# Kernel optimization log

Measured on AMD Instinct MI355X. Metric: run time of the kernel, lower is better.

Reference implementation:

```python
"""Hybrid interleaved diffusion backbone: 4 layers over latent tokens with a context prefix.

Layer i uses token mixer (i mod 2): 0 = windowed grouped-query attention with per-head sink
logits and 2-D axial rotary (latent queries also read all context keys in the same softmax);
1 = order-2 Hyena gated long convolution (bidirectional implicit filters applied via FFT,
context and latent as separate sequences). Every layer is followed by a PEER product-key
expert-retrieval channel mixer. adaLN (shift, scale, gate) from SiLU(c) for latent tokens
and from SiLU(c_ctx) for context tokens, through the same per-layer linear map.

Inputs: x (BATCH, SEQ, D_MODEL), c (BATCH, D_MODEL), ctx (BATCH, CTX_LEN, D_MODEL),
c_ctx (D_MODEL,), plus per-layer parameters. Output: (BATCH, SEQ, D_MODEL).
"""
import math
import jax, jax.numpy as jnp
from jax import lax

D_MODEL = 2048
BATCH = 8
SEQ = 2048
DEPTH = 4

GRID_W = 64
CTX_LEN = 256
N_MIXERS = 2
N_MODS = 6
RMS_EPS = 1e-6
NEG_INF = -1e30
HEAD_DIM = 128
N_Q_HEADS = D_MODEL // HEAD_DIM
N_KV_HEADS = 4
GQA_GROUP = N_Q_HEADS // N_KV_HEADS
WINDOW = 128
ATTN_BLOCK = 128
ROPE_BASE = 10000.0
HY_ORDER = 2
HY_SHORT_W = 3
HY_EMB_BANDS = 16
HY_EMB_DIM = 1 + 2 * HY_EMB_BANDS
HY_FILTER_HIDDEN = 64
HY_INNER_MLPS = 2
HY_MOD_SHIFT = 0.05
HY_N_DIR = 2
PEER_HEADS = 8
PEER_N_KEYS = 128
PEER_N_EXPERTS = PEER_N_KEYS * PEER_N_KEYS
PEER_D_KEY = 256
PEER_HALF = PEER_D_KEY // 2
PEER_TOPK = 16
PEER_CHUNK = 128

N_ATTN_LAYERS = (DEPTH + N_MIXERS - 1) // N_MIXERS
N_HYENA_LAYERS = DEPTH // N_MIXERS


def rms_norm(x, g):
    xf = x.astype(jnp.float32)
    y = xf * lax.rsqrt(jnp.mean(xf * xf, axis=-1, keepdims=True) + RMS_EPS)
    return (y * g.astype(jnp.float32)).astype(x.dtype)


def modulate(h, g, shift, scale):
    return rms_norm(h, g) * (1 + scale) + shift


def axial_rope_tables(seq_len):
    rows = seq_len // GRID_W
    row = jnp.repeat(jnp.arange(rows), GRID_W).astype(jnp.float32)
    col = jnp.tile(jnp.arange(GRID_W), rows).astype(jnp.float32)
    n_freq = HEAD_DIM // 4
    inv = ROPE_BASE ** (-jnp.arange(n_freq, dtype=jnp.float32) / n_freq)
    ar, ac = row[:, None] * inv, col[:, None] * inv
    ang = jnp.concatenate([ar, ar, ac, ac], axis=-1)
    return jnp.cos(ang), jnp.sin(ang)


def apply_rope(x, cos, sin):
    x1, x2, x3, x4 = jnp.split(x, 4, axis=-1)
    rot = jnp.concatenate([-x2, x1, -x4, x3], axis=-1)
    out = x.astype(jnp.float32) * cos[:, None, :] + rot.astype(jnp.float32) * sin[:, None, :]
    return out.astype(x.dtype)


def sink_softmax(s, sink):
    m = jnp.maximum(jnp.max(s, axis=-1, keepdims=True), sink)
    p = jnp.exp(s - m)
    return p / (jnp.sum(p, axis=-1, keepdims=True) + jnp.exp(sink - m))


def windowed_gqa_with_sink(h_lat, h_ctx, w_qkv, w_o, sink, with_ctx_queries):
    B, L, _ = h_lat.shape
    C = h_ctx.shape[1]
    nb = L // ATTN_BLOCK
    qd, kvd = N_Q_HEADS * HEAD_DIM, N_KV_HEADS * HEAD_DIM
    scale = HEAD_DIM ** -0.5
    sink = sink.astype(jnp.float32).reshape(N_KV_HEADS, GQA_GROUP, 1, 1)

    q_l, k_l, v_l = jnp.split(h_lat @ w_qkv, [qd, qd + kvd], axis=-1)
    cos, sin = axial_rope_tables(L)
    q_l = apply_rope(q_l.reshape(B, L, N_Q_HEADS, HEAD_DIM), cos, sin)
    k_l = apply_rope(k_l.reshape(B, L, N_KV_HEADS, HEAD_DIM), cos, sin)
    v_l = v_l.reshape(B, L, N_KV_HEADS, HEAD_DIM)

    k_c, v_c = jnp.split(h_ctx @ w_qkv[:, qd:], 2, axis=-1)
    k_c = k_c.reshape(B, C, N_KV_HEADS, HEAD_DIM)
    v_c = v_c.reshape(B, C, N_KV_HEADS, HEAD_DIM)

    qb = q_l.reshape(B, nb, ATTN_BLOCK, N_KV_HEADS, GQA_GROUP, HEAD_DIM)

    def band(t):
        tp = jnp.pad(t, ((0, 0), (ATTN_BLOCK, ATTN_BLOCK), (0, 0), (0, 0)))
        tp = tp.reshape(B, nb + 2, ATTN_BLOCK, N_KV_HEADS, HEAD_DIM)
        return jnp.concatenate([tp[:, :-2], tp[:, 1:-1], tp[:, 2:]], axis=2)

    kw, vw = band(k_l), band(v_l)
    s_win = jnp.einsum('bnqhgd,bnkhd->bnhgqk', qb, kw, preferred_element_type=jnp.float32) * scale
    a = jnp.arange(ATTN_BLOCK)[:, None]
    kb = jnp.arange(3 * ATTN_BLOCK)[None, :]
    near = jnp.abs(kb - a - ATTN_BLOCK) <= WINDOW
    kpos = (jnp.arange(nb)[:, None, None] - 1) * ATTN_BLOCK + kb[None]
    valid = near[None] & (kpos >= 0) & (kpos < L)
    s_win = jnp.where(valid[None, :, None, None], s_win, NEG_INF)
    s_ctx = jnp.einsum('bnqhgd,bkhd->bnhgqk', qb, k_c, preferred_element_type=jnp.float32) * scale

    p = sink_softmax(jnp.concatenate([s_win, s_ctx], axis=-1), sink).astype(v_l.dtype)
    p_win, p_ctx = p[..., :3 * ATTN_BLOCK], p[..., 3 * ATTN_BLOCK:]
    o = (jnp.einsum('bnhgqk,bnkhd->bnqhgd', p_win, vw)
         + jnp.einsum('bnhgqk,bkhd->bnqhgd', p_ctx, v_c))
    y_lat = o.reshape(B, L, qd) @ w_o

    y_ctx = None
    if with_ctx_queries:
        q_c = (h_ctx @ w_qkv[:, :qd]).reshape(B, C, N_KV_HEADS, GQA_GROUP, HEAD_DIM)
        s_cc = jnp.einsum('bqhgd,bkhd->bhgqk', q_c, k_c, preferred_element_type=jnp.float32) * scale
        p_cc = sink_softmax(s_cc, sink).astype(v_c.dtype)
        y_ctx = jnp.einsum('bhgqk,bkhd->bqhgd', p_cc, v_c).reshape(B, C, qd) @ w_o
    return y_lat, y_ctx


def centred_short_conv(x, w, b):
    L = x.shape[1]
    r = HY_SHORT_W // 2
    xp = jnp.pad(x, ((0, 0), (r, r), (0, 0)))
    out = b
    for j in range(HY_SHORT_W):
        out = out + xp[:, j:j + L] * w[j]
    return out


def hyena_filter_spectra(L, f_w1, f_b1, f_w2, f_b2, f_w3, decay):
    f32 = jnp.float32
    t = jnp.arange(L, dtype=f32)
    t01 = t / L
    bands = jnp.arange(1, HY_EMB_BANDS + 1, dtype=f32)
    ang = 2.0 * math.pi * t[:, None] * bands[None, :] / L
    z = jnp.concatenate([t01[:, None], jnp.cos(ang), jnp.sin(ang)], axis=-1)
    h = jnp.sin(z @ f_w1.astype(f32) + f_b1.astype(f32))
    for i in range(HY_INNER_MLPS):
        h = jnp.sin(h @ f_w2[i].astype(f32) + f_b2[i].astype(f32))
    h = (h @ f_w3.astype(f32)).reshape(L, HY_ORDER, HY_N_DIR, D_MODEL)
    window = jnp.exp(-t01[:, None, None] * jnp.abs(decay.astype(f32))[None]) + HY_MOD_SHIFT
    h = h * window[:, :, None, :]
    fwd, bwd = h[:, :, 0], h[:, :, 1]
    filt2l = jnp.concatenate([fwd, jnp.zeros((1, HY_ORDER, D_MODEL), f32), bwd[1:][::-1]], axis=0)
    return jnp.fft.rfft(filt2l, axis=0)


def long_conv(z, spec, bias):
    L = z.shape[1]
    zf = z.astype(jnp.float32)
    y = jnp.fft.irfft(jnp.fft.rfft(zf, n=2 * L, axis=1) * spec[None], n=2 * L, axis=1)[:, :L]
    return (y + zf * bias.astype(jnp.float32)).astype(z.dtype)


def hyena_sequence(h, w_in, conv_w, conv_b, f_w1, f_b1, f_w2, f_b2, f_w3, decay, fbias, w_out):
    L = h.shape[1]
    u = centred_short_conv(h @ w_in, conv_w, conv_b)
    v, x1, x2 = jnp.split(u, 3, axis=-1)
    spec = hyena_filter_spectra(L, f_w1, f_b1, f_w2, f_b2, f_w3, decay)
    z = x1 * long_conv(v, spec[:, 0], fbias[0])
    y = x2 * long_conv(z, spec[:, 1], fbias[1])
    return y @ w_out


def peer_ffn(h, w_q, keys1, keys2, u_tab, v_tab):
    B, L, D = h.shape
    chunks = h.reshape((B * L) // PEER_CHUNK, PEER_CHUNK, D)

    def one_chunk(xc):
        q = (xc @ w_q).reshape(PEER_CHUNK, PEER_HEADS, PEER_D_KEY)
        q1, q2 = q[..., :PEER_HALF], q[..., PEER_HALF:]
        s1 = jnp.einsum('chd,hkd->chk', q1, keys1, preferred_element_type=jnp.float32)
        s2 = jnp.einsum('chd,hkd->chk', q2, keys2, preferred_element_type=jnp.float32)
        v1, i1 = lax.top_k(s1, PEER_TOPK)
        v2, i2 = lax.top_k(s2, PEER_TOPK)
        cand_s = (v1[..., :, None] + v2[..., None, :]).reshape(PEER_CHUNK, PEER_HEADS, PEER_TOPK * PEER_TOPK)
        cand_i = (i1[..., :, None] * PEER_N_KEYS + i2[..., None, :]).reshape(PEER_CHUNK, PEER_HEADS, PEER_TOPK * PEER_TOPK)
        top_s, pos = lax.top_k(cand_s, PEER_TOPK)
        idx = jnp.take_along_axis(cand_i, pos, axis=-1)
        g = jax.nn.softmax(top_s, axis=-1)
        u = jnp.take(u_tab, idx, axis=0)
        act = jax.nn.gelu(jnp.einsum('chkd,cd->chk', u, xc, preferred_element_type=jnp.float32), approximate=False)
        v = jnp.take(v_tab, idx, axis=0)
        return jnp.einsum('chk,chkd->cd', (g * act).astype(xc.dtype), v)

    return lax.map(one_chunk, chunks).reshape(B, L, D)


def setup_inputs(seed: int = 0) -> dict:
    key = jax.random.key(seed)
    ks = jax.random.split(key, 32)
    f32 = jnp.float32
    D = D_MODEL
    qkv_w = N_Q_HEADS * HEAD_DIM + 2 * N_KV_HEADS * HEAD_DIM

    def nrm(k, shape, s):
        return jax.random.normal(k, shape, f32) * s

    decay_base = jnp.abs(jnp.linspace(math.log(1e-2) / 0.3, math.log(1e-2) / 1.5, D, dtype=f32))
    return {
        "x": nrm(ks[0], (BATCH, SEQ, D), 1.0),
        "c": nrm(ks[1], (BATCH, D), 1.0),
        "ctx": nrm(ks[2], (BATCH, CTX_LEN, D), 1.0),
        "c_ctx": nrm(ks[3], (D,), 1.0),
        "ada_w": nrm(ks[4], (DEPTH, D, N_MODS * D), 0.5 * D ** -0.5),
        "ada_b": nrm(ks[5], (DEPTH, N_MODS * D), 0.02),
        "norm_mix_g": 1.0 + nrm(ks[6], (DEPTH, D), 0.02),
        "norm_ffn_g": 1.0 + nrm(ks[7], (DEPTH, D), 0.02),
        "final_g": 1.0 + nrm(ks[8], (D,), 0.02),
        "attn_w_qkv": nrm(ks[9], (N_ATTN_LAYERS, D, qkv_w), D ** -0.5),
        "attn_w_o": nrm(ks[10], (N_ATTN_LAYERS, N_Q_HEADS * HEAD_DIM, D), (N_Q_HEADS * HEAD_DIM) ** -0.5),
        "attn_sink": nrm(ks[11], (N_ATTN_LAYERS, N_Q_HEADS), 1.0),
        "hy_w_in": nrm(ks[12], (N_HYENA_LAYERS, D, 3 * D), D ** -0.5),
        "hy_conv_w": nrm(ks[13], (N_HYENA_LAYERS, HY_SHORT_W, 3 * D), HY_SHORT_W ** -0.5),
        "hy_conv_b": nrm(ks[14], (N_HYENA_LAYERS, 3 * D), 0.02),
        "hy_f_w1": nrm(ks[15], (N_HYENA_LAYERS, HY_EMB_DIM, HY_FILTER_HIDDEN), HY_EMB_DIM ** -0.5),
        "hy_f_b1": nrm(ks[16], (N_HYENA_LAYERS, HY_FILTER_HIDDEN), 0.1),
        "hy_f_w2": nrm(ks[17], (N_HYENA_LAYERS, HY_INNER_MLPS, HY_FILTER_HIDDEN, HY_FILTER_HIDDEN), HY_FILTER_HIDDEN ** -0.5),
        "hy_f_b2": nrm(ks[18], (N_HYENA_LAYERS, HY_INNER_MLPS, HY_FILTER_HIDDEN), 0.1),
        "hy_f_w3": nrm(ks[19], (N_HYENA_LAYERS, HY_FILTER_HIDDEN, HY_ORDER * HY_N_DIR * D), 0.01),
        "hy_decay": decay_base[None, None, :] * (1.0 + nrm(ks[20], (N_HYENA_LAYERS, HY_ORDER, D), 0.05)),
        "hy_fbias": nrm(ks[21], (N_HYENA_LAYERS, HY_ORDER, D), 0.1),
        "hy_w_out": nrm(ks[22], (N_HYENA_LAYERS, D, D), D ** -0.5),
        "peer_w_q": nrm(ks[23], (DEPTH, D, PEER_HEADS * PEER_D_KEY), D ** -0.5),
        "peer_keys1": nrm(ks[24], (DEPTH, PEER_HEADS, PEER_N_KEYS, PEER_HALF), PEER_HALF ** -0.5),
        "peer_keys2": nrm(ks[25], (DEPTH, PEER_HEADS, PEER_N_KEYS, PEER_HALF), PEER_HALF ** -0.5),
        "peer_u": nrm(ks[26], (DEPTH, PEER_N_EXPERTS, D), D ** -0.5),
        "peer_v": nrm(ks[27], (DEPTH, PEER_N_EXPERTS, D), 0.25),
    }


def reference(x, c, ctx, c_ctx, ada_w, ada_b, norm_mix_g, norm_ffn_g, final_g,
              attn_w_qkv, attn_w_o, attn_sink,
              hy_w_in, hy_conv_w, hy_conv_b, hy_f_w1, hy_f_b1, hy_f_w2, hy_f_b2, hy_f_w3,
              hy_decay, hy_fbias, hy_w_out,
              peer_w_q, peer_keys1, peer_keys2, peer_u, peer_v):
    D = D_MODEL
    last_attn = max(i for i in range(DEPTH) if i % N_MIXERS == 0)
    cond_lat = jax.nn.silu(c)[:, None, :]
    cond_ctx = jax.nn.silu(c_ctx)[None, None, :]
    h_lat, h_ctx = x, ctx
    for i in range(DEPTH):
        is_attn = (i % N_MIXERS) == 0
        j = i // N_MIXERS
        ctx_update = i < last_attn
        sh1, sc1, g1, sh2, sc2, g2 = jnp.split(cond_lat @ ada_w[i] + ada_b[i], N_MODS, axis=-1)
        a_lat = modulate(h_lat, norm_mix_g[i], sh1, sc1)
        if ctx_update:
            csh1, csc1, cg1, csh2, csc2, cg2 = jnp.split(cond_ctx @ ada_w[i] + ada_b[i], N_MODS, axis=-1)
        else:
            csh1, csc1 = jnp.split(cond_ctx @ ada_w[i][:, :2 * D] + ada_b[i][:2 * D], 2, axis=-1)

        if is_attn:
            a_ctx = modulate(h_ctx, norm_mix_g[i], csh1, csc1)
            y_lat, y_ctx = windowed_gqa_with_sink(a_lat, a_ctx, attn_w_qkv[j], attn_w_o[j],
                                                  attn_sink[j], ctx_update)
        else:
            hy_args = (hy_w_in[j], hy_conv_w[j], hy_conv_b[j], hy_f_w1[j], hy_f_b1[j], hy_f_w2[j],
                       hy_f_b2[j], hy_f_w3[j], hy_decay[j], hy_fbias[j], hy_w_out[j])
            y_lat = hyena_sequence(a_lat, *hy_args)
            y_ctx = None
            if ctx_update:
                a_ctx = modulate(h_ctx, norm_mix_g[i], csh1, csc1)
                y_ctx = hyena_sequence(a_ctx, *hy_args)

        peer_args = (peer_w_q[i], peer_keys1[i], peer_keys2[i], peer_u[i], peer_v[i])
        h_lat = h_lat + g1 * y_lat
        h_lat = h_lat + g2 * peer_ffn(modulate(h_lat, norm_ffn_g[i], sh2, sc2), *peer_args)
        if ctx_update:
            h_ctx = h_ctx + cg1 * y_ctx
            h_ctx = h_ctx + cg2 * peer_ffn(modulate(h_ctx, norm_ffn_g[i], csh2, csc2), *peer_args)
    return rms_norm(h_lat, final_g)
```

## Files before the change

### kernel.hip

```cpp
#include <hip/hip_runtime.h>
#include <stdint.h>
#include <stdio.h>

typedef unsigned short bf16_t;
typedef short bf16x8 __attribute__((ext_vector_type(8)));
typedef float f32x4 __attribute__((ext_vector_type(4)));
typedef unsigned u32x4 __attribute__((ext_vector_type(4)));
typedef unsigned u32x2 __attribute__((ext_vector_type(2)));

#define DI __device__ __forceinline__

constexpr int DM = 2048;
constexpr int NB = 8;
constexpr int SEQ = 2048;
constexpr int CTX = 256;
constexpr int T_LAT = NB * SEQ;
constexpr int T_CTX = NB * CTX;
constexpr int T_ALL = T_LAT + T_CTX;
constexpr int NMOD = 6;
constexpr int HD = 128, NQH = 16, NKVH = 4;
constexpr int QKVW = 3072;
constexpr int PH = 8, PNK = 128, PTOPK = 16;
constexpr int NEXP = 16384;

DI bf16_t f2bf(float f) { unsigned u = __float_as_uint(f); u += 0x7fffu + ((u >> 16) & 1u); return (bf16_t)(u >> 16); }
DI float bf2f(bf16_t b) { return __uint_as_float(((unsigned)b) << 16); }
DI float wave_sum(float v) { for (int o = 32; o >= 1; o >>= 1) v += __shfl_xor(v, o); return v; }
DI float wave_max(float v) { for (int o = 32; o >= 1; o >>= 1) v = fmaxf(v, __shfl_xor(v, o)); return v; }

__host__ __device__ inline int head_perm(int p) { const int G = p >> 5, half = (p >> 4) & 1, j = p & 15; const int base = (G & 1) * 16 + (G >> 1) * 64; return base + j + 32 * half; }

struct WS {
    size_t bar, cond, ada, rope, h, a, q, k, vt, o, ut, yt, idx, gate, wqkv, wo, win, wout, wq, filt, filtc, h3, pu, pv, end;
};
static WS make_ws() {
    WS w; size_t p = 0;
    auto take = [&](size_t bytes) { size_t r = p; p += (bytes + 255) & ~(size_t)255; return r; };
    w.bar = take(64 * 1024);
    w.cond = take((size_t)9 * DM * 4);
    w.ada = take((size_t)4 * 9 * NMOD * DM * 4);
    w.rope = take((size_t)64 * 32 * 8);
    w.h = take((size_t)T_ALL * DM * 4);
    w.a = take((size_t)T_ALL * DM * 2);
    w.q = take((size_t)T_ALL * DM * 2);
    w.k = take((size_t)T_ALL * 512 * 2);
    w.vt = take((size_t)512 * T_ALL * 2);
    w.o = take((size_t)T_ALL * DM * 2);
    w.ut = take((size_t)3 * DM * T_ALL * 2);
    w.yt = take((size_t)DM * T_ALL * 2);
    w.idx = take((size_t)T_ALL * 128 * 4);
    w.gate = take((size_t)T_ALL * 128 * 4);
    w.wqkv = take((size_t)2 * QKVW * DM * 2);
    w.wo = take((size_t)2 * DM * DM * 2);
    w.win = take((size_t)2 * 3 * DM * DM * 2);
    w.wout = take((size_t)2 * DM * DM * 2);
    w.wq = take((size_t)4 * DM * DM * 2);
    w.filt = take((size_t)2 * 2 * DM * 4096 * 2);
    w.filtc = take((size_t)2 * DM * 512 * 2);
    w.h3 = take((size_t)2 * (SEQ + CTX) * 64 * 4);
    w.pu = take((size_t)NEXP * DM * 2);
    w.pv = take((size_t)NEXP * DM * 2);
    w.end = p;
    return w;
}

__global__ void k_cond(const float* __restrict__ c, const float* __restrict__ c_ctx, float* __restrict__ cond) {
    const int i = blockIdx.x * 256 + threadIdx.x;
    if (i < 9 * DM) { const float v = i < 8 * DM ? c[i] : c_ctx[i - 8 * DM]; cond[i] = v / (1.0f + expf(-v)); }
}
__global__ void k_ada(const float* __restrict__ cond, const float* __restrict__ ada_w, const float* __restrict__ ada_b, float* __restrict__ ada) {
    const int gid = blockIdx.x * 256 + threadIdx.x;
    const int i = gid / (NMOD * DM), n = gid % (NMOD * DM);
    float acc[9];
#pragma unroll
    for (int b = 0; b < 9; ++b) acc[b] = 0.f;
    const float* w = ada_w + (size_t)i * DM * NMOD * DM + n;
    for (int k = 0; k < DM; ++k) {
        const float wv = w[(size_t)k * NMOD * DM];
#pragma unroll
        for (int b = 0; b < 9; ++b) acc[b] += cond[b * DM + k] * wv;
    }
    const float bb = ada_b[i * NMOD * DM + n];
#pragma unroll
    for (int b = 0; b < 9; ++b) ada[((size_t)i * 9 + b) * NMOD * DM + n] = acc[b] + bb;
}
__global__ void k_wt(const float* __restrict__ W, bf16_t* __restrict__ Wt, int K, int N, int nperm) {
    __shared__ float tile[64][65];
    const int n0 = blockIdx.x * 64, k0 = blockIdx.y * 64, tx = threadIdx.x & 63, ty = threadIdx.x >> 6;
    const int n = n0 + tx; const int src = n < nperm ? (n & ~127) + head_perm(n & 127) : n;
    for (int kk = ty; kk < 64; kk += 4) tile[kk][tx] = W[(size_t)(k0 + kk) * N + src];
    __syncthreads();
    for (int nn = ty; nn < 64; nn += 4) Wt[(size_t)(n0 + nn) * K + k0 + tx] = f2bf(tile[tx][nn]);
}
__global__ void k_rope(float2* __restrict__ rope) {
    const int i = blockIdx.x * 256 + threadIdx.x; if (i >= 64 * 32) return;
    const int pos = i >> 5, f = i & 31; const float inv = powf(10000.0f, -(float)f / 32.0f); const float ang = (float)pos * inv;
    rope[i] = make_float2(cosf(ang), sinf(ang));
}
__global__ void k_cvt(const float* __restrict__ src, bf16_t* __restrict__ dst, size_t n8) {
    for (size_t i = (size_t)blockIdx.x * blockDim.x + threadIdx.x; i < n8; i += (size_t)gridDim.x * blockDim.x) {
        const float4 a = ((const float4*)src)[2 * i], b = ((const float4*)src)[2 * i + 1];
        u32x4 o; o.x = f2bf(a.x) | ((unsigned)f2bf(a.y) << 16); o.y = f2bf(a.z) | ((unsigned)f2bf(a.w) << 16); o.z = f2bf(b.x) | ((unsigned)f2bf(b.y) << 16); o.w = f2bf(b.z) | ((unsigned)f2bf(b.w) << 16);
        ((u32x4*)dst)[i] = o;
    }
}
__global__ void k_hy_h3(const float* __restrict__ w1, const float* __restrict__ b1, const float* __restrict__ w2, const float* __restrict__ b2, float* __restrict__ h3, int L) {
    __shared__ float z[33]; __shared__ float ha[64]; __shared__ float hb[64];
    const int t = blockIdx.x, j = threadIdx.x;
    if (j == 0) z[0] = (float)t / (float)L;
    if (j >= 1 && j <= 16) { const float ang = 2.0f * 3.14159265358979323846f * (float)t * (float)j / (float)L; z[j] = cosf(ang); z[16 + j] = sinf(ang); }
    __syncthreads();
    float s = b1[j];
    for (int k = 0; k < 33; ++k) s += z[k] * w1[k * 64 + j];
    ha[j] = sinf(s); __syncthreads();
    s = b2[j];
    for (int k = 0; k < 64; ++k) s += ha[k] * w2[k * 64 + j];
    hb[j] = sinf(s); __syncthreads();
    s = b2[64 + j];
    for (int k = 0; k < 64; ++k) s += hb[k] * w2[64 * 64 + k * 64 + j];
    h3[(size_t)t * 64 + j] = sinf(s);
}
__global__ void k_hy_filt(const float* __restrict__ h3, const float* __restrict__ w3, const float* __restrict__ decay, const float* __restrict__ fbias, bf16_t* __restrict__ G, int L) {
    __shared__ float tile[64][65];
    const int m0 = blockIdx.x * 64, d0 = blockIdx.y * 64, o = blockIdx.z, tx = threadIdx.x & 63, ty = threadIdx.x >> 6;
    const int d = d0 + tx; const float dec = fabsf(decay[o * DM + d]); const float fb = fbias[o * DM + d];
    for (int mm = ty; mm < 64; mm += 4) {
        const int m = m0 + mm, lag = L - m; float val = 0.f;
        if (m != 0) {
            const int t = lag >= 0 ? lag : -lag, dir = lag >= 0 ? 0 : 1; const int col = o * 2 * DM + dir * DM + d;
            float s = 0.f;
            for (int k = 0; k < 64; ++k) s += h3[(size_t)t * 64 + k] * w3[(size_t)k * 4 * DM + col];
            val = s * (expf(-((float)t / (float)L) * dec) + 0.05f);
            if (lag == 0) val += fb;
        }
        tile[mm][tx] = val;
    }
    __syncthreads();
    for (int dd = ty; dd < 64; dd += 4) G[((size_t)o * DM + d0 + dd) * (2 * L) + m0 + tx] = f2bf(tile[tx][dd]);
}

__global__ void k_normmod(const float* __restrict__ h, const float* __restrict__ g, const float* __restrict__ adaL, int sh_off, int sc_off, bf16_t* __restrict__ a, int row0, int nrows) {
    const int wid = (blockIdx.x * blockDim.x + threadIdx.x) >> 6, lane = threadIdx.x & 63;
    if (wid >= nrows) return;
    const int r = row0 + wid; const int bi = r < T_LAT ? r / SEQ : 8;
    const float* x = h + (size_t)r * DM; const float* sh = adaL + (size_t)bi * NMOD * DM + sh_off; const float* sc = adaL + (size_t)bi * NMOD * DM + sc_off;
    float4 v[8]; float ss = 0.f;
#pragma unroll
    for (int i = 0; i < 8; ++i) { v[i] = *(const float4*)(x + i * 256 + lane * 4); ss += v[i].x * v[i].x + v[i].y * v[i].y + v[i].z * v[i].z + v[i].w * v[i].w; }
    ss = wave_sum(ss); const float inv = rsqrtf(ss / (float)DM + 1e-6f);
#pragma unroll
    for (int i = 0; i < 8; ++i) { const int c = i * 256 + lane * 4; const float4 gg = *(const float4*)(g + c), s1 = *(const float4*)(sc + c), s0 = *(const float4*)(sh + c);
        u32x2 o; o.x = f2bf(v[i].x * inv * gg.x * (1.f + s1.x) + s0.x) | ((unsigned)f2bf(v[i].y * inv * gg.y * (1.f + s1.y) + s0.y) << 16);
        o.y = f2bf(v[i].z * inv * gg.z * (1.f + s1.z) + s0.z) | ((unsigned)f2bf(v[i].w * inv * gg.w * (1.f + s1.w) + s0.w) << 16);
        *(u32x2*)(a + (size_t)r * DM + c) = o; }
}
__global__ void k_final(const float* __restrict__ h, const float* __restrict__ g, float* __restrict__ out) {
    const int r = (blockIdx.x * blockDim.x + threadIdx.x) >> 6, lane = threadIdx.x & 63;
    if (r >= T_LAT) return;
    const float* x = h + (size_t)r * DM; float4 v[8]; float ss = 0.f;
#pragma unroll
    for (int i = 0; i < 8; ++i) { v[i] = *(const float4*)(x + i * 256 + lane * 4); ss += v[i].x * v[i].x + v[i].y * v[i].y + v[i].z * v[i].z + v[i].w * v[i].w; }
    ss = wave_sum(ss); const float inv = rsqrtf(ss / (float)DM + 1e-6f);
#pragma unroll
    for (int i = 0; i < 8; ++i) { const int c = i * 256 + lane * 4; const float4 gg = *(const float4*)(g + c);
        *(float4*)(out + (size_t)r * DM + c) = make_float4(v[i].x * inv * gg.x, v[i].y * inv * gg.y, v[i].z * inv * gg.z, v[i].w * inv * gg.w); }
}

template <class Epi> __global__ __launch_bounds__(256) void k_gemm_simple(const bf16_t* __restrict__ A, const bf16_t* __restrict__ Bt, int M, int N, int K, Epi E) {
    const int lane = threadIdx.x & 63, w = threadIdx.x >> 6, fr = lane & 15, fq = lane >> 4;
    const int row0 = blockIdx.y * 64 + w * 16, col0 = blockIdx.x * 64;
    f32x4 acc[4];
#pragma unroll
    for (int i = 0; i < 4; ++i) acc[i] = (f32x4){0.f, 0.f, 0.f, 0.f};
    const bf16_t* ap = A + (size_t)(row0 + fr) * K + fq * 8;
    const bf16_t* bp = Bt + (size_t)(col0 + fr) * K + fq * 8;
    for (int k = 0; k < K; k += 32) {
        const bf16x8 a = *(const bf16x8*)(ap + k);
#pragma unroll
        for (int i = 0; i < 4; ++i) { const bf16x8 b = *(const bf16x8*)(bp + (size_t)i * 16 * K + k); acc[i] = __builtin_amdgcn_mfma_f32_16x16x32_bf16(a, b, acc[i], 0, 0, 0); }
    }
#pragma unroll
    for (int j = 0; j < 4; ++j) E(row0 + fq * 4 + j, col0 + fr, acc[0][j], acc[1][j], acc[2][j], acc[3][j]);
}
struct EpiQKV {
    bf16_t* Q; bf16_t* Kb; bf16_t* Vt; const float2* rope;
    DI void operator()(int r, int c, float v0, float v1, float v2, float v3) const {
        if (c < 2560) {
            if (r < T_LAT) {
                const int t = r % SEQ, ri = t >> 6, ci = t & 63;
                const int G = (c & 127) >> 5;
                const int j = c & 15;
                {   const int f = (G & 1) * 16 + j; const float2 cs = rope[((G >> 1) ? ci : ri) * 32 + f];
                    const float lo = v0, hi = v1; v0 = lo * cs.x - hi * cs.y; v1 = hi * cs.x + lo * cs.y; }
                {   const int G2 = G + 1; const int f = (G2 & 1) * 16 + j; const float2 cs = rope[((G2 >> 1) ? ci : ri) * 32 + f];
                    const float lo = v2, hi = v3; v2 = lo * cs.x - hi * cs.y; v3 = hi * cs.x + lo * cs.y; }
            }
            bf16_t* dst = c < 2048 ? Q + (size_t)r * DM + c : Kb + (size_t)r * 512 + (c - 2048);
            dst[0] = f2bf(v0); dst[16] = f2bf(v1); dst[32] = f2bf(v2); dst[48] = f2bf(v3);
        } else {
            const int cv = c - 2560;
            Vt[(size_t)(cv) * T_ALL + r] = f2bf(v0); Vt[(size_t)(cv + 16) * T_ALL + r] = f2bf(v1); Vt[(size_t)(cv + 32) * T_ALL + r] = f2bf(v2); Vt[(size_t)(cv + 48) * T_ALL + r] = f2bf(v3);
        }
    }
};
struct EpiRes {
    const float* base; float* hout; const float* adaL; int g_off; int pad_;
    DI void operator()(int r, int c, float v0, float v1, float v2, float v3) const {
        const int bi = r < T_LAT ? r / SEQ : 8; const float* g = adaL + (size_t)bi * NMOD * DM + g_off + c; const size_t o = (size_t)r * DM + c;
        hout[o] = base[o] + g[0] * v0; hout[o + 16] = base[o + 16] + g[16] * v1; hout[o + 32] = base[o + 32] + g[32] * v2; hout[o + 48] = base[o + 48] + g[48] * v3;
    }
};
struct EpiBf {
    bf16_t* O; int ldc; int pad_;
    DI void operator()(int r, int c, float v0, float v1, float v2, float v3) const { bf16_t* d = O + (size_t)r * ldc + c; d[0] = f2bf(v0); d[16] = f2bf(v1); d[32] = f2bf(v2); d[48] = f2bf(v3); }
};
struct EpiBfT {
    bf16_t* O; int ldr; int pad_;
    DI void operator()(int r, int c, float v0, float v1, float v2, float v3) const { O[(size_t)c * ldr + r] = f2bf(v0); O[(size_t)(c + 16) * ldr + r] = f2bf(v1); O[(size_t)(c + 32) * ldr + r] = f2bf(v2); O[(size_t)(c + 48) * ldr + r] = f2bf(v3); }
};

__global__ __launch_bounds__(256) void k_attn_naive(const bf16_t* __restrict__ Q, const bf16_t* __restrict__ Kb, const bf16_t* __restrict__ Vt, const float* __restrict__ sink, bf16_t* __restrict__ O, int row0) {
    __shared__ float qs[4][128]; __shared__ float ps[4][520];
    const int r = row0 + blockIdx.x, kvh = blockIdx.y, w = threadIdx.x >> 6, lane = threadIdx.x & 63, hq = kvh * 4 + w;
    int lo, nwin, cbase;
    if (r < T_LAT) { const int b = r / SEQ, t = r % SEQ; const int tlo = t - 128 < 0 ? 0 : t - 128, thi = t + 128 > SEQ - 1 ? SEQ - 1 : t + 128; lo = b * SEQ + tlo; nwin = thi - tlo + 1; cbase = T_LAT + b * CTX; }
    else { const int b = (r - T_LAT) / CTX; lo = 0; nwin = 0; cbase = T_LAT + b * CTX; }
    const int nk = nwin + CTX;
    qs[w][lane] = bf2f(Q[(size_t)r * DM + hq * 128 + lane]); qs[w][lane + 64] = bf2f(Q[(size_t)r * DM + hq * 128 + 64 + lane]);
    __syncthreads();
    const float scale = 0.08838834764831845f;
    float mx = -3.0e38f;
    for (int kk = lane; kk < nk; kk += 64) {
        const int kr = kk < nwin ? lo + kk : cbase + (kk - nwin);
        const bf16_t* kp = Kb + (size_t)kr * 512 + kvh * 128; float s = 0.f;
        for (int d8 = 0; d8 < 16; ++d8) { const bf16x8 kv = *(const bf16x8*)(kp + d8 * 8);
#pragma unroll
            for (int j = 0; j < 8; ++j) s += qs[w][d8 * 8 + j] * bf2f((bf16_t)kv[j]); }
        s *= scale; ps[w][kk] = s; mx = fmaxf(mx, s);
    }
    const float sk = sink[hq];
    mx = fmaxf(wave_max(mx), sk);
    float sum = 0.f;
    for (int kk = lane; kk < nk; kk += 64) { const float p = expf(ps[w][kk] - mx); ps[w][kk] = p; sum += p; }
    sum = wave_sum(sum) + expf(sk - mx);
    __syncthreads();
    const float inv = 1.0f / sum;
#pragma unroll
    for (int dd = 0; dd < 2; ++dd) {
        const int d = lane + 64 * dd; const bf16_t* vp = Vt + (size_t)(kvh * 128 + d) * T_ALL; float acc = 0.f;
        for (int kk = 0; kk < nwin; ++kk) acc += ps[w][kk] * bf2f(vp[lo + kk]);
        for (int kk = 0; kk < CTX; ++kk) acc += ps[w][nwin + kk] * bf2f(vp[cbase + kk]);
        O[(size_t)r * DM + hq * 128 + d] = f2bf(acc * inv);
    }
}

template <int L> __global__ __launch_bounds__(256) void k_hyena_naive(const bf16_t* __restrict__ Ut, const float* __restrict__ cw, const float* __restrict__ cb, const bf16_t* __restrict__ G, bf16_t* __restrict__ Y, int tok0) {
    __shared__ float sv[L], sx1[L], sx2[L]; __shared__ float g0[2 * L], g1[2 * L];
    const int d = blockIdx.x, b = blockIdx.y, tid = threadIdx.x; const int base = tok0 + b * L;
    for (int part = 0; part < 3; ++part) {
        const int ch = part * DM + d; const bf16_t* u = Ut + (size_t)ch * T_ALL + base; const float w0 = cw[ch], w1 = cw[3 * DM + ch], w2 = cw[6 * DM + ch], bb = cb[ch];
        float* dst = part == 0 ? sv : (part == 1 ? sx1 : sx2);
        for (int t = tid; t < L; t += 256) { const float xm = t > 0 ? bf2f(u[t - 1]) : 0.f, x0 = bf2f(u[t]), xp = t < L - 1 ? bf2f(u[t + 1]) : 0.f; dst[t] = bb + w0 * xm + w1 * x0 + w2 * xp; }
    }
    for (int m = tid; m < 2 * L; m += 256) { g0[m] = bf2f(G[((size_t)0 * DM + d) * (2 * L) + m]); g1[m] = bf2f(G[((size_t)1 * DM + d) * (2 * L) + m]); }
    __syncthreads();
    constexpr int NO = L / 256;
    float acc[NO];
#pragma unroll
    for (int i = 0; i < NO; ++i) acc[i] = 0.f;
    for (int s = 0; s < L; ++s) { const float zv = sv[s];
#pragma unroll
        for (int i = 0; i < NO; ++i) acc[i] += g0[L - (tid + 256 * i) + s] * zv; }
    __syncthreads();
#pragma unroll
    for (int i = 0; i < NO; ++i) { const int t = tid + 256 * i; sv[t] = bf2f(f2bf(sx1[t] * acc[i])); acc[i] = 0.f; }
    __syncthreads();
    for (int s = 0; s < L; ++s) { const float zv = sv[s];
#pragma unroll
        for (int i = 0; i < NO; ++i) acc[i] += g1[L - (tid + 256 * i) + s] * zv; }
#pragma unroll
    for (int i = 0; i < NO; ++i) { const int t = tid + 256 * i; Y[(size_t)(base + t) * DM + d] = f2bf(sx2[t] * acc[i]); }
}

__global__ __launch_bounds__(256) void k_peer_topk_naive(const bf16_t* __restrict__ qb, const float* __restrict__ keys1, const float* __restrict__ keys2, int* __restrict__ idx, float* __restrict__ gate, int row0) {
    __shared__ float qs[2048]; __shared__ float sc[16][128]; __shared__ float tv[16][16]; __shared__ int ti[16][16]; __shared__ float cand[8][256];
    const int r = row0 + blockIdx.x, tid = threadIdx.x;
    for (int i = tid; i < 2048; i += 256) qs[i] = bf2f(qb[(size_t)r * DM + i]);
    __syncthreads();
    for (int e = tid; e < 2048; e += 256) {
        const int list = e >> 7, key = e & 127, h = list >> 1, half = list & 1;
        const float* kp = (half ? keys2 : keys1) + ((size_t)h * 128 + key) * 128; const float* qp = qs + h * 256 + half * 128; float s = 0.f;
        for (int d = 0; d < 128; ++d) s += qp[d] * kp[d];
        sc[list][key] = s;
    }
    __syncthreads();
    if (tid < 16) {
        for (int k = 0; k < 16; ++k) { float best = -3.0e38f; int bi = 0;
            for (int j = 0; j < 128; ++j) { const float v = sc[tid][j]; if (v > best) { best = v; bi = j; } }
            tv[tid][k] = best; ti[tid][k] = bi; sc[tid][bi] = -3.0e38f; }
    }
    __syncthreads();
    for (int e = tid; e < 2048; e += 256) { const int h = e >> 8, p = e & 255; cand[h][p] = tv[2 * h][p >> 4] + tv[2 * h + 1][p & 15]; }
    __syncthreads();
    if (tid < 8) {
        float ts[16]; int tp[16];
        float mx = 0.f, sum = 0.f;
#pragma unroll
        for (int k = 0; k < 16; ++k) { float best = -3.0e38f; int bp = 0;
            for (int j = 0; j < 256; ++j) { const float v = cand[tid][j]; if (v > best) { best = v; bp = j; } }
            ts[k] = best; tp[k] = bp; cand[tid][bp] = -3.0e38f; if (k == 0) mx = best; }
#pragma unroll
        for (int k = 0; k < 16; ++k) { ts[k] = expf(ts[k] - mx); sum += ts[k]; }
#pragma unroll
        for (int k = 0; k < 16; ++k) { const int p = tp[k]; idx[(size_t)r * 128 + tid * 16 + k] = ti[2 * tid][p >> 4] * 128 + ti[2 * tid + 1][p & 15]; gate[(size_t)r * 128 + tid * 16 + k] = ts[k] / sum; }
    }
}
__global__ __launch_bounds__(256) void k_peer_gather_naive(const bf16_t* __restrict__ a, const int* __restrict__ idx, const float* __restrict__ gate, const float* __restrict__ ut, const float* __restrict__ vt,
                                                           const float* __restrict__ adaL, int g_off, float* __restrict__ hio, int row0, int nrows) {
    const int wid = (blockIdx.x * blockDim.x + threadIdx.x) >> 6, lane = threadIdx.x & 63;
    if (wid >= nrows) return;
    const int r = row0 + wid; const int bi = r < T_LAT ? r / SEQ : 8;
    float x[32], acc[32];
#pragma unroll
    for (int c = 0; c < 4; ++c) { const bf16x8 v = *(const bf16x8*)(a + (size_t)r * DM + c * 512 + lane * 8);
#pragma unroll
        for (int j = 0; j < 8; ++j) { x[c * 8 + j] = bf2f((bf16_t)v[j]); acc[c * 8 + j] = 0.f; } }
    for (int e = 0; e < 128; ++e) {
        const int id = idx[(size_t)r * 128 + e]; const float gt = gate[(size_t)r * 128 + e];
        const float* up = ut + (size_t)id * DM; const float* vp = vt + (size_t)id * DM; float s = 0.f;
#pragma unroll
        for (int c = 0; c < 4; ++c) { const float4 u0 = *(const float4*)(up + c * 512 + lane * 8), u1 = *(const float4*)(up + c * 512 + lane * 8 + 4);
            s += x[c * 8 + 0] * u0.x + x[c * 8 + 1] * u0.y + x[c * 8 + 2] * u0.z + x[c * 8 + 3] * u0.w + x[c * 8 + 4] * u1.x + x[c * 8 + 5] * u1.y + x[c * 8 + 6] * u1.z + x[c * 8 + 7] * u1.w; }
        s = wave_sum(s);
        const float wgt = gt * (0.5f * s * (1.0f + erff(s * 0.70710678118654752f)));
#pragma unroll
        for (int c = 0; c < 4; ++c) { const float4 v0 = *(const float4*)(vp + c * 512 + lane * 8), v1 = *(const float4*)(vp + c * 512 + lane * 8 + 4);
            acc[c * 8 + 0] += wgt * v0.x; acc[c * 8 + 1] += wgt * v0.y; acc[c * 8 + 2] += wgt * v0.z; acc[c * 8 + 3] += wgt * v0.w; acc[c * 8 + 4] += wgt * v1.x; acc[c * 8 + 5] += wgt * v1.y; acc[c * 8 + 6] += wgt * v1.z; acc[c * 8 + 7] += wgt * v1.w; }
    }
    const float* g2 = adaL + (size_t)bi * NMOD * DM + g_off; float* hp = hio + (size_t)r * DM;
#pragma unroll
    for (int c = 0; c < 4; ++c)
#pragma unroll
        for (int j = 0; j < 8; ++j) { const int col = c * 512 + lane * 8 + j; hp[col] += g2[col] * acc[c * 8 + j]; }
}

extern "C" void kernel_launch(void* const* d_in, const int* in_sizes, int n_in, void* d_out, int out_size, void* d_ws, size_t ws_size, hipStream_t stream) {
    static WS w = make_ws();
    if (ws_size < w.end) { fprintf(stderr, "kernel_launch: workspace too small: %zu < %zu\n", ws_size, w.end); return; }
    unsigned char* ws = (unsigned char*)d_ws;
    const float* x = (const float*)d_in[0]; const float* c = (const float*)d_in[1]; const float* ctx = (const float*)d_in[2]; const float* c_ctx = (const float*)d_in[3];
    const float* ada_w = (const float*)d_in[4]; const float* ada_b = (const float*)d_in[5]; const float* norm_mix_g = (const float*)d_in[6]; const float* norm_ffn_g = (const float*)d_in[7];
    const float* final_g = (const float*)d_in[8]; const float* attn_w_qkv = (const float*)d_in[9]; const float* attn_w_o = (const float*)d_in[10]; const float* attn_sink = (const float*)d_in[11];
    const float* hy_w_in = (const float*)d_in[12]; const float* hy_conv_w = (const float*)d_in[13]; const float* hy_conv_b = (const float*)d_in[14]; const float* hy_f_w1 = (const float*)d_in[15];
    const float* hy_f_b1 = (const float*)d_in[16]; const float* hy_f_w2 = (const float*)d_in[17]; const float* hy_f_b2 = (const float*)d_in[18]; const float* hy_f_w3 = (const float*)d_in[19];
    const float* hy_decay = (const float*)d_in[20]; const float* hy_fbias = (const float*)d_in[21]; const float* hy_w_out = (const float*)d_in[22]; const float* peer_w_q = (const float*)d_in[23];
    const float* peer_keys1 = (const float*)d_in[24]; const float* peer_keys2 = (const float*)d_in[25]; const float* peer_u = (const float*)d_in[26]; const float* peer_v = (const float*)d_in[27];
    float* out = (float*)d_out;
    float* cond = (float*)(ws + w.cond); float* ada = (float*)(ws + w.ada); float2* rope = (float2*)(ws + w.rope); float* h = (float*)(ws + w.h);
    bf16_t* a = (bf16_t*)(ws + w.a); bf16_t* q = (bf16_t*)(ws + w.q); bf16_t* kb = (bf16_t*)(ws + w.k); bf16_t* vt = (bf16_t*)(ws + w.vt); bf16_t* o = (bf16_t*)(ws + w.o);
    bf16_t* ut = (bf16_t*)(ws + w.ut); int* idx = (int*)(ws + w.idx); float* gate = (float*)(ws + w.gate);
    bf16_t* wqkv = (bf16_t*)(ws + w.wqkv); bf16_t* wo = (bf16_t*)(ws + w.wo); bf16_t* win = (bf16_t*)(ws + w.win); bf16_t* wout = (bf16_t*)(ws + w.wout); bf16_t* wq = (bf16_t*)(ws + w.wq);
    bf16_t* filt = (bf16_t*)(ws + w.filt); bf16_t* filtc = (bf16_t*)(ws + w.filtc); float* h3 = (float*)(ws + w.h3);

    k_cond<<<(9 * DM + 255) / 256, 256, 0, stream>>>(c, c_ctx, cond);
    k_ada<<<4 * NMOD * DM / 256, 256, 0, stream>>>(cond, ada_w, ada_b, ada);
    k_rope<<<8, 256, 0, stream>>>(rope);
    for (int j = 0; j < 2; ++j) {
        k_wt<<<dim3(QKVW / 64, DM / 64), 256, 0, stream>>>(attn_w_qkv + (size_t)j * DM * QKVW, wqkv + (size_t)j * QKVW * DM, DM, QKVW, 2560);
        k_wt<<<dim3(DM / 64, DM / 64), 256, 0, stream>>>(attn_w_o + (size_t)j * DM * DM, wo + (size_t)j * DM * DM, DM, DM, 0);
        k_wt<<<dim3(3 * DM / 64, DM / 64), 256, 0, stream>>>(hy_w_in + (size_t)j * DM * 3 * DM, win + (size_t)j * 3 * DM * DM, DM, 3 * DM, 0);
        k_wt<<<dim3(DM / 64, DM / 64), 256, 0, stream>>>(hy_w_out + (size_t)j * DM * DM, wout + (size_t)j * DM * DM, DM, DM, 0);
        float* h3l = h3 + (size_t)j * (SEQ + CTX) * 64;
        k_hy_h3<<<SEQ, 64, 0, stream>>>(hy_f_w1 + j * 33 * 64, hy_f_b1 + j * 64, hy_f_w2 + j * 2 * 64 * 64, hy_f_b2 + j * 2 * 64, h3l, SEQ);
        k_hy_filt<<<dim3(2 * SEQ / 64, DM / 64, 2), 256, 0, stream>>>(h3l, hy_f_w3 + (size_t)j * 64 * 4 * DM, hy_decay + j * 2 * DM, hy_fbias + j * 2 * DM, filt + (size_t)j * 2 * DM * 4096, SEQ);
        if (j == 0) {
            k_hy_h3<<<CTX, 64, 0, stream>>>(hy_f_w1, hy_f_b1, hy_f_w2, hy_f_b2, h3l + SEQ * 64, CTX);
            k_hy_filt<<<dim3(2 * CTX / 64, DM / 64, 2), 256, 0, stream>>>(h3l + SEQ * 64, hy_f_w3, hy_decay, hy_fbias, filtc, CTX);
        }
    }
    for (int i = 0; i < 4; ++i) k_wt<<<dim3(DM / 64, DM / 64), 256, 0, stream>>>(peer_w_q + (size_t)i * DM * DM, wq + (size_t)i * DM * DM, DM, DM, 0);
    (void)hipMemcpyAsync(h, x, (size_t)T_LAT * DM * 4, hipMemcpyDeviceToDevice, stream);
    (void)hipMemcpyAsync(h + (size_t)T_LAT * DM, ctx, (size_t)T_CTX * DM * 4, hipMemcpyDeviceToDevice, stream);

    for (int i = 0; i < 4; ++i) {
        const bool is_attn = (i % 2) == 0, ctx_upd = i < 2; const int j = i / 2;
        const float* adaL = ada + (size_t)i * 9 * NMOD * DM;
        const int rows_a = i <= 2 ? T_ALL : T_LAT;
        const int rows_u = ctx_upd ? T_ALL : T_LAT;
        k_normmod<<<rows_a / 4, 256, 0, stream>>>(h, norm_mix_g + i * DM, adaL, 0, DM, a, 0, rows_a);
        if (is_attn) {
            EpiQKV e1{q, kb, vt, rope};
            k_gemm_simple<EpiQKV><<<dim3(QKVW / 64, T_ALL / 64), 256, 0, stream>>>(a, wqkv + (size_t)j * QKVW * DM, T_ALL, QKVW, DM, e1);
            k_attn_naive<<<dim3(rows_u, NKVH), 256, 0, stream>>>(q, kb, vt, attn_sink + j * NQH, o, 0);
            EpiRes e2{h, h, adaL, 2 * DM, 0};
            k_gemm_simple<EpiRes><<<dim3(DM / 64, rows_u / 64), 256, 0, stream>>>(o, wo + (size_t)j * DM * DM, rows_u, DM, DM, e2);
        } else {
            EpiBfT e1{ut, T_ALL, 0};
            k_gemm_simple<EpiBfT><<<dim3(3 * DM / 64, rows_u / 64), 256, 0, stream>>>(a, win + (size_t)j * 3 * DM * DM, rows_u, 3 * DM, DM, e1);
            k_hyena_naive<SEQ><<<dim3(DM, NB), 256, 0, stream>>>(ut, hy_conv_w + (size_t)j * 9 * DM, hy_conv_b + (size_t)j * 3 * DM, filt + (size_t)j * 2 * DM * 4096, o, 0);
            if (ctx_upd) k_hyena_naive<CTX><<<dim3(DM, NB), 256, 0, stream>>>(ut, hy_conv_w + (size_t)j * 9 * DM, hy_conv_b + (size_t)j * 3 * DM, filtc, o, T_LAT);
            EpiRes e2{h, h, adaL, 2 * DM, 0};
            k_gemm_simple<EpiRes><<<dim3(DM / 64, rows_u / 64), 256, 0, stream>>>(o, wout + (size_t)j * DM * DM, rows_u, DM, DM, e2);
        }
        k_normmod<<<rows_u / 4, 256, 0, stream>>>(h, norm_ffn_g + i * DM, adaL, 3 * DM, 4 * DM, a, 0, rows_u);
        EpiBf e3{q, DM, 0};
        k_gemm_simple<EpiBf><<<dim3(DM / 64, rows_u / 64), 256, 0, stream>>>(a, wq + (size_t)i * DM * DM, rows_u, DM, DM, e3);
        k_peer_topk_naive<<<rows_u, 256, 0, stream>>>(q, peer_keys1 + (size_t)i * 8 * 128 * 128, peer_keys2 + (size_t)i * 8 * 128 * 128, idx, gate, 0);
        k_peer_gather_naive<<<rows_u / 4, 256, 0, stream>>>(a, idx, gate, peer_u + (size_t)i * NEXP * DM, peer_v + (size_t)i * NEXP * DM, adaL, 5 * DM, h, 0, rows_u);
    }
    k_final<<<T_LAT / 4, 256, 0, stream>>>(h, final_g, out);
}
```

Measured before the change: 96.22 ms.

## Fuse the whole forward pass into one persistent megakernel with XCD-aware grid barriers

Replaces the sequence of separate kernel launches (preprocessing, GEMMs, attention, Hyena, PEER, norms) with a single persistent kernel, one block per CU. Stages are separated by a hierarchical per-XCD software grid barrier built on atomics, and each stage loops over virtual blocks. This removes launch overhead and inter-kernel gaps. In exchange, every stage now runs at one 512-thread block per CU, so the naive kernels lose occupancy, and the spin barriers add synchronization cost and risk (a timeout escape is included).

Result: slower. 105.7 ms (+9.9%).

```diff
diff --git a/kernel.hip b/kernel.hip
--- a/kernel.hip
+++ b/kernel.hip
@@ -33,154 +33,232 @@
 struct WS {
     size_t bar, cond, ada, rope, h, a, q, k, vt, o, ut, yt, idx, gate, wqkv, wo, win, wout, wq, filt, filtc, h3, pu, pv, end;
 };
-static WS make_ws() {
-    WS w; size_t p = 0;
-    auto take = [&](size_t bytes) { size_t r = p; p += (bytes + 255) & ~(size_t)255; return r; };
-    w.bar = take(64 * 1024);
-    w.cond = take((size_t)9 * DM * 4);
-    w.ada = take((size_t)4 * 9 * NMOD * DM * 4);
-    w.rope = take((size_t)64 * 32 * 8);
-    w.h = take((size_t)T_ALL * DM * 4);
-    w.a = take((size_t)T_ALL * DM * 2);
-    w.q = take((size_t)T_ALL * DM * 2);
-    w.k = take((size_t)T_ALL * 512 * 2);
-    w.vt = take((size_t)512 * T_ALL * 2);
-    w.o = take((size_t)T_ALL * DM * 2);
-    w.ut = take((size_t)3 * DM * T_ALL * 2);
-    w.yt = take((size_t)DM * T_ALL * 2);
-    w.idx = take((size_t)T_ALL * 128 * 4);
-    w.gate = take((size_t)T_ALL * 128 * 4);
-    w.wqkv = take((size_t)2 * QKVW * DM * 2);
-    w.wo = take((size_t)2 * DM * DM * 2);
-    w.win = take((size_t)2 * 3 * DM * DM * 2);
-    w.wout = take((size_t)2 * DM * DM * 2);
-    w.wq = take((size_t)4 * DM * DM * 2);
-    w.filt = take((size_t)2 * 2 * DM * 4096 * 2);
-    w.filtc = take((size_t)2 * DM * 512 * 2);
-    w.h3 = take((size_t)2 * (SEQ + CTX) * 64 * 4);
-    w.pu = take((size_t)NEXP * DM * 2);
-    w.pv = take((size_t)NEXP * DM * 2);
+constexpr size_t ws_take(size_t& p, size_t bytes) { size_t r = p; p += (bytes + 255) & ~(size_t)255; return r; }
+constexpr WS make_ws() {
+    WS w{}; size_t p = 0;
+    w.bar = ws_take(p, 64 * 1024);
+    w.cond = ws_take(p, (size_t)9 * DM * 4);
+    w.ada = ws_take(p, (size_t)4 * 9 * NMOD * DM * 4);
+    w.rope = ws_take(p, (size_t)64 * 32 * 8);
+    w.h = ws_take(p, (size_t)T_ALL * DM * 4);
+    w.a = ws_take(p, (size_t)T_ALL * DM * 2);
+    w.q = ws_take(p, (size_t)T_ALL * DM * 2);
+    w.k = ws_take(p, (size_t)T_ALL * 512 * 2);
+    w.vt = ws_take(p, (size_t)512 * T_ALL * 2);
+    w.o = ws_take(p, (size_t)T_ALL * DM * 2);
+    w.ut = ws_take(p, (size_t)3 * DM * T_ALL * 2);
+    w.yt = ws_take(p, (size_t)DM * T_ALL * 2);
+    w.idx = ws_take(p, (size_t)T_ALL * 128 * 4);
+    w.gate = ws_take(p, (size_t)T_ALL * 128 * 4);
+    w.wqkv = ws_take(p, (size_t)2 * QKVW * DM * 2);
+    w.wo = ws_take(p, (size_t)2 * DM * DM * 2);
+    w.win = ws_take(p, (size_t)2 * 3 * DM * DM * 2);
+    w.wout = ws_take(p, (size_t)2 * DM * DM * 2);
+    w.wq = ws_take(p, (size_t)4 * DM * DM * 2);
+    w.filt = ws_take(p, (size_t)2 * 2 * DM * 4096 * 2);
+    w.filtc = ws_take(p, (size_t)2 * DM * 512 * 2);
+    w.h3 = ws_take(p, (size_t)2 * (SEQ + CTX) * 64 * 4);
+    w.pu = ws_take(p, (size_t)NEXP * DM * 2);
+    w.pv = ws_take(p, (size_t)NEXP * DM * 2);
     w.end = p;
     return w;
 }
-
-__global__ void k_cond(const float* __restrict__ c, const float* __restrict__ c_ctx, float* __restrict__ cond) {
-    const int i = blockIdx.x * 256 + threadIdx.x;
-    if (i < 9 * DM) { const float v = i < 8 * DM ? c[i] : c_ctx[i - 8 * DM]; cond[i] = v / (1.0f + expf(-v)); }
-}
-__global__ void k_ada(const float* __restrict__ cond, const float* __restrict__ ada_w, const float* __restrict__ ada_b, float* __restrict__ ada) {
-    const int gid = blockIdx.x * 256 + threadIdx.x;
-    const int i = gid / (NMOD * DM), n = gid % (NMOD * DM);
-    float acc[9];
-#pragma unroll
-    for (int b = 0; b < 9; ++b) acc[b] = 0.f;
-    const float* w = ada_w + (size_t)i * DM * NMOD * DM + n;
-    for (int k = 0; k < DM; ++k) {
-        const float wv = w[(size_t)k * NMOD * DM];
-#pragma unroll
-        for (int b = 0; b < 9; ++b) acc[b] += cond[b * DM + k] * wv;
-    }
-    const float bb = ada_b[i * NMOD * DM + n];
-#pragma unroll
-    for (int b = 0; b < 9; ++b) ada[((size_t)i * 9 + b) * NMOD * DM + n] = acc[b] + bb;
-}
-__global__ void k_wt(const float* __restrict__ W, bf16_t* __restrict__ Wt, int K, int N, int nperm) {
-    __shared__ float tile[64][65];
-    const int n0 = blockIdx.x * 64, k0 = blockIdx.y * 64, tx = threadIdx.x & 63, ty = threadIdx.x >> 6;
-    const int n = n0 + tx; const int src = n < nperm ? (n & ~127) + head_perm(n & 127) : n;
-    for (int kk = ty; kk < 64; kk += 4) tile[kk][tx] = W[(size_t)(k0 + kk) * N + src];
+constexpr WS W = make_ws();
+
+#define XB_TMO      128
+#define XB_XCNT(j)  (256  + 64 * (j))
+#define XB_XSUB(j)  (1280 + 64 * (j))
+#define XB_XGEN(j)  (2304 + 64 * (j))
+#define XB_TOP      3328
+#define XB_TOPGEN   3392
+#define XCD_BAR_WORDS 3456
+#define XB_SPIN_CAP (1u << 21)
+#define LAS __attribute__((address_space(3)))
+__device__ __forceinline__ unsigned xb_ld(unsigned* p)              { return __hip_atomic_load(p, __ATOMIC_RELAXED, __HIP_MEMORY_SCOPE_AGENT); }
+__device__ __forceinline__ unsigned xb_add(unsigned* p, unsigned v) { return __hip_atomic_fetch_add(p, v, __ATOMIC_RELAXED, __HIP_MEMORY_SCOPE_AGENT); }
+__device__ __forceinline__ unsigned xb_xcc_id() { return (unsigned)__builtin_amdgcn_s_getreg((3 << 11) | 20) & 0xFu; }
+#define XB_SPIN(cond, bar) do { unsigned _sp = 0; while (cond) { __builtin_amdgcn_s_sleep(1); \
+    if ((++_sp & 255u) == 0u) { if (xb_ld(&(bar)[XB_TMO])) break; if (_sp > XB_SPIN_CAP) { atomicAdd(&(bar)[XB_TMO], 1u); break; } } } } while (0)
+struct XcdBarrier { unsigned* bar; unsigned x; volatile LAS unsigned* st; };
+__device__ __forceinline__ XcdBarrier xcd_barrier_post(unsigned* bar, volatile LAS unsigned* st) {
+    XcdBarrier b; b.bar = bar; b.x = xb_xcc_id(); b.st = st;
+    if (threadIdx.x == 0) (void)xb_add(&bar[XB_XCNT(b.x)], 1u);
+    return b;
+}
+__device__ __forceinline__ void xcd_barrier_complete(unsigned* bar, unsigned x, unsigned& nloc, unsigned& nx) {
+    const unsigned G = gridDim.x * gridDim.y * gridDim.z;
+    unsigned sum, cnt, mine, sp = 0u;
+    for (;;) {
+        sum = 0u; cnt = 0u; mine = 0u;
+#pragma unroll
+        for (unsigned j = 0; j < 16; ++j) { const unsigned c = xb_ld(&bar[XB_XCNT(j)]); sum += c; cnt += (c > 0u) ? 1u : 0u; mine = (j == x) ? c : mine; }
+        if (sum == G) break;
+        __builtin_amdgcn_s_sleep(1);
+        if ((++sp & 255u) == 0u) { if (xb_ld(&bar[XB_TMO])) break; if (sp > XB_SPIN_CAP) { atomicAdd(&bar[XB_TMO], 1u); break; } }
+    }
+    nloc = mine > 0u ? mine : 1u; nx = cnt > 0u ? cnt : 1u;
+}
+__device__ __forceinline__ void xcd_barrier(const XcdBarrier& b) {
+    asm volatile("s_waitcnt vmcnt(0)" ::: "memory");
     __syncthreads();
-    for (int nn = ty; nn < 64; nn += 4) Wt[(size_t)(n0 + nn) * K + k0 + tx] = f2bf(tile[tx][nn]);
-}
-__global__ void k_rope(float2* __restrict__ rope) {
-    const int i = blockIdx.x * 256 + threadIdx.x; if (i >= 64 * 32) return;
-    const int pos = i >> 5, f = i & 31; const float inv = powf(10000.0f, -(float)f / 32.0f); const float ang = (float)pos * inv;
-    rope[i] = make_float2(cosf(ang), sinf(ang));
-}
-__global__ void k_cvt(const float* __restrict__ src, bf16_t* __restrict__ dst, size_t n8) {
-    for (size_t i = (size_t)blockIdx.x * blockDim.x + threadIdx.x; i < n8; i += (size_t)gridDim.x * blockDim.x) {
-        const float4 a = ((const float4*)src)[2 * i], b = ((const float4*)src)[2 * i + 1];
-        u32x4 o; o.x = f2bf(a.x) | ((unsigned)f2bf(a.y) << 16); o.y = f2bf(a.z) | ((unsigned)f2bf(a.w) << 16); o.z = f2bf(b.x) | ((unsigned)f2bf(b.y) << 16); o.w = f2bf(b.z) | ((unsigned)f2bf(b.w) << 16);
-        ((u32x4*)dst)[i] = o;
-    }
-}
-__global__ void k_hy_h3(const float* __restrict__ w1, const float* __restrict__ b1, const float* __restrict__ w2, const float* __restrict__ b2, float* __restrict__ h3, int L) {
-    __shared__ float z[33]; __shared__ float ha[64]; __shared__ float hb[64];
-    const int t = blockIdx.x, j = threadIdx.x;
-    if (j == 0) z[0] = (float)t / (float)L;
-    if (j >= 1 && j <= 16) { const float ang = 2.0f * 3.14159265358979323846f * (float)t * (float)j / (float)L; z[j] = cosf(ang); z[16 + j] = sinf(ang); }
+    if (threadIdx.x == 0) {
+        unsigned* bar = b.bar;
+        __builtin_amdgcn_s_waitcnt(0);
+        unsigned nloc = b.st[0], nx = b.st[1];
+        if (nloc == 0u) { xcd_barrier_complete(bar, b.x, nloc, nx); b.st[0] = nloc; b.st[1] = nx; }
+        const unsigned old = xb_add(&bar[XB_XSUB(b.x)], 1u);
+        const unsigned gen = old / nloc;
+        if (old + 1u == (gen + 1u) * nloc) {
+            __builtin_amdgcn_fence(__ATOMIC_RELEASE, "agent");
+            asm volatile("s_waitcnt vmcnt(0)" ::: "memory");
+            const unsigned og = xb_add(&bar[XB_TOP], 1u);
+            const unsigned tg = og / nx;
+            if (og + 1u == (tg + 1u) * nx) xb_add(&bar[XB_TOPGEN], 1u);
+            else XB_SPIN(xb_ld(&bar[XB_TOPGEN]) == tg, bar);
+            __builtin_amdgcn_fence(__ATOMIC_ACQUIRE, "agent");
+            xb_add(&bar[XB_XGEN(b.x)], 1u);
+            asm volatile("s_waitcnt vmcnt(0)" ::: "memory");
+        } else {
+            XB_SPIN(xb_ld(&bar[XB_XGEN(b.x)]) == gen, bar);
+            __builtin_amdgcn_fence(__ATOMIC_ACQUIRE, "agent");
+            asm volatile("s_waitcnt vmcnt(0)" ::: "memory");
+        }
+    }
     __syncthreads();
-    float s = b1[j];
-    for (int k = 0; k < 33; ++k) s += z[k] * w1[k * 64 + j];
-    ha[j] = sinf(s); __syncthreads();
-    s = b2[j];
-    for (int k = 0; k < 64; ++k) s += ha[k] * w2[k * 64 + j];
-    hb[j] = sinf(s); __syncthreads();
-    s = b2[64 + j];
-    for (int k = 0; k < 64; ++k) s += hb[k] * w2[64 * 64 + k * 64 + j];
-    h3[(size_t)t * 64 + j] = sinf(s);
-}
-__global__ void k_hy_filt(const float* __restrict__ h3, const float* __restrict__ w3, const float* __restrict__ decay, const float* __restrict__ fbias, bf16_t* __restrict__ G, int L) {
-    __shared__ float tile[64][65];
-    const int m0 = blockIdx.x * 64, d0 = blockIdx.y * 64, o = blockIdx.z, tx = threadIdx.x & 63, ty = threadIdx.x >> 6;
-    const int d = d0 + tx; const float dec = fabsf(decay[o * DM + d]); const float fb = fbias[o * DM + d];
-    for (int mm = ty; mm < 64; mm += 4) {
-        const int m = m0 + mm, lag = L - m; float val = 0.f;
-        if (m != 0) {
-            const int t = lag >= 0 ? lag : -lag, dir = lag >= 0 ? 0 : 1; const int col = o * 2 * DM + dir * DM + d;
-            float s = 0.f;
-            for (int k = 0; k < 64; ++k) s += h3[(size_t)t * 64 + k] * w3[(size_t)k * 4 * DM + col];
-            val = s * (expf(-((float)t / (float)L) * dec) + 0.05f);
-            if (lag == 0) val += fb;
-        }
-        tile[mm][tx] = val;
-    }
-    __syncthreads();
-    for (int dd = ty; dd < 64; dd += 4) G[((size_t)o * DM + d0 + dd) * (2 * L) + m0 + tx] = f2bf(tile[tx][dd]);
-}
-
-__global__ void k_normmod(const float* __restrict__ h, const float* __restrict__ g, const float* __restrict__ adaL, int sh_off, int sc_off, bf16_t* __restrict__ a, int row0, int nrows) {
-    const int wid = (blockIdx.x * blockDim.x + threadIdx.x) >> 6, lane = threadIdx.x & 63;
-    if (wid >= nrows) return;
-    const int r = row0 + wid; const int bi = r < T_LAT ? r / SEQ : 8;
-    const float* x = h + (size_t)r * DM; const float* sh = adaL + (size_t)bi * NMOD * DM + sh_off; const float* sc = adaL + (size_t)bi * NMOD * DM + sc_off;
-    float4 v[8]; float ss = 0.f;
-#pragma unroll
-    for (int i = 0; i < 8; ++i) { v[i] = *(const float4*)(x + i * 256 + lane * 4); ss += v[i].x * v[i].x + v[i].y * v[i].y + v[i].z * v[i].z + v[i].w * v[i].w; }
-    ss = wave_sum(ss); const float inv = rsqrtf(ss / (float)DM + 1e-6f);
-#pragma unroll
-    for (int i = 0; i < 8; ++i) { const int c = i * 256 + lane * 4; const float4 gg = *(const float4*)(g + c), s1 = *(const float4*)(sc + c), s0 = *(const float4*)(sh + c);
-        u32x2 o; o.x = f2bf(v[i].x * inv * gg.x * (1.f + s1.x) + s0.x) | ((unsigned)f2bf(v[i].y * inv * gg.y * (1.f + s1.y) + s0.y) << 16);
-        o.y = f2bf(v[i].z * inv * gg.z * (1.f + s1.z) + s0.z) | ((unsigned)f2bf(v[i].w * inv * gg.w * (1.f + s1.w) + s0.w) << 16);
-        *(u32x2*)(a + (size_t)r * DM + c) = o; }
-}
-__global__ void k_final(const float* __restrict__ h, const float* __restrict__ g, float* __restrict__ out) {
-    const int r = (blockIdx.x * blockDim.x + threadIdx.x) >> 6, lane = threadIdx.x & 63;
-    if (r >= T_LAT) return;
-    const float* x = h + (size_t)r * DM; float4 v[8]; float ss = 0.f;
-#pragma unroll
-    for (int i = 0; i < 8; ++i) { v[i] = *(const float4*)(x + i * 256 + lane * 4); ss += v[i].x * v[i].x + v[i].y * v[i].y + v[i].z * v[i].z + v[i].w * v[i].w; }
-    ss = wave_sum(ss); const float inv = rsqrtf(ss / (float)DM + 1e-6f);
-#pragma unroll
-    for (int i = 0; i < 8; ++i) { const int c = i * 256 + lane * 4; const float4 gg = *(const float4*)(g + c);
-        *(float4*)(out + (size_t)r * DM + c) = make_float4(v[i].x * inv * gg.x, v[i].y * inv * gg.y, v[i].z * inv * gg.z, v[i].w * inv * gg.w); }
-}
-
-template <class Epi> __global__ __launch_bounds__(256) void k_gemm_simple(const bf16_t* __restrict__ A, const bf16_t* __restrict__ Bt, int M, int N, int K, Epi E) {
-    const int lane = threadIdx.x & 63, w = threadIdx.x >> 6, fr = lane & 15, fq = lane >> 4;
-    const int row0 = blockIdx.y * 64 + w * 16, col0 = blockIdx.x * 64;
-    f32x4 acc[4];
-#pragma unroll
-    for (int i = 0; i < 4; ++i) acc[i] = (f32x4){0.f, 0.f, 0.f, 0.f};
-    const bf16_t* ap = A + (size_t)(row0 + fr) * K + fq * 8;
-    const bf16_t* bp = Bt + (size_t)(col0 + fr) * K + fq * 8;
-    for (int k = 0; k < K; k += 32) {
-        const bf16x8 a = *(const bf16x8*)(ap + k);
-#pragma unroll
-        for (int i = 0; i < 4; ++i) { const bf16x8 b = *(const bf16x8*)(bp + (size_t)i * 16 * K + k); acc[i] = __builtin_amdgcn_mfma_f32_16x16x32_bf16(a, b, acc[i], 0, 0, 0); }
-    }
-#pragma unroll
-    for (int j = 0; j < 4; ++j) E(row0 + fq * 4 + j, col0 + fr, acc[0][j], acc[1][j], acc[2][j], acc[3][j]);
+}
+
+struct VB { int vb, nvb, vtid; unsigned char* lds; };
+#define VB_LOOP(u, n) for (int _it = 0, u = V.vb; _it < ((n) + V.nvb - 1) / V.nvb; ++_it, u += V.nvb)
+
+DI void p_cond(const VB& V, const float* __restrict__ c, const float* __restrict__ c_ctx, float* __restrict__ cond) {
+    for (int i = V.vb * 256 + V.vtid; i < 9 * DM; i += V.nvb * 256) { const float v = i < 8 * DM ? c[i] : c_ctx[i - 8 * DM]; cond[i] = v / (1.0f + expf(-v)); }
+}
+DI void p_ada(const VB& V, const float* __restrict__ cond, const float* __restrict__ ada_w, const float* __restrict__ ada_b, float* __restrict__ ada) {
+    for (int gid = V.vb * 256 + V.vtid; gid < 4 * NMOD * DM; gid += V.nvb * 256) {
+        const int i = gid / (NMOD * DM), n = gid % (NMOD * DM);
+        float acc[9];
+#pragma unroll
+        for (int b = 0; b < 9; ++b) acc[b] = 0.f;
+        const float* w = ada_w + (size_t)i * DM * NMOD * DM + n;
+        for (int k = 0; k < DM; ++k) {
+            const float wv = w[(size_t)k * NMOD * DM];
+#pragma unroll
+            for (int b = 0; b < 9; ++b) acc[b] += cond[b * DM + k] * wv;
+        }
+        const float bb = ada_b[i * NMOD * DM + n];
+#pragma unroll
+        for (int b = 0; b < 9; ++b) ada[((size_t)i * 9 + b) * NMOD * DM + n] = acc[b] + bb;
+    }
+}
+DI void p_wt(const VB& V, const float* __restrict__ W, bf16_t* __restrict__ Wt, int K, int N, int nperm) {
+    float (*tile)[65] = (float (*)[65])V.lds;
+    const int ntn = N / 64, ntk = K / 64, tx = V.vtid & 63, ty = V.vtid >> 6;
+    VB_LOOP(u, ntn * ntk) {
+        const bool act = u < ntn * ntk; const int n0 = (u % ntn) * 64, k0 = (u / ntn) * 64;
+        if (act) { const int n = n0 + tx; const int src = n < nperm ? (n & ~127) + head_perm(n & 127) : n;
+            for (int kk = ty; kk < 64; kk += 4) tile[kk][tx] = W[(size_t)(k0 + kk) * N + src]; }
+        __syncthreads();
+        if (act) for (int nn = ty; nn < 64; nn += 4) Wt[(size_t)(n0 + nn) * K + k0 + tx] = f2bf(tile[tx][nn]);
+        __syncthreads();
+    }
+}
+DI void p_rope(const VB& V, float2* __restrict__ rope) {
+    for (int i = V.vb * 256 + V.vtid; i < 64 * 32; i += V.nvb * 256) {
+        const int pos = i >> 5, f = i & 31; const float inv = powf(10000.0f, -(float)f / 32.0f); const float ang = (float)pos * inv;
+        rope[i] = make_float2(cosf(ang), sinf(ang)); }
+}
+DI void p_hy_h3(const VB& V, const float* __restrict__ w1, const float* __restrict__ b1, const float* __restrict__ w2, const float* __restrict__ b2, float* __restrict__ h3, int L) {
+    const int wv = V.vtid >> 6, j = V.vtid & 63;
+    float* z = (float*)V.lds + wv * 256; float* ha = z + 64; float* hb = z + 128;
+    const int nw = V.nvb * 4, w0 = V.vb * 4 + wv;
+    for (int it = 0; it < (L + nw - 1) / nw; ++it) {
+        const int t = it * nw + w0; const bool act = t < L;
+        if (act) { if (j == 0) z[0] = (float)t / (float)L;
+            if (j >= 1 && j <= 16) { const float ang = 2.0f * 3.14159265358979323846f * (float)t * (float)j / (float)L; z[j] = cosf(ang); z[16 + j] = sinf(ang); } }
+        __syncthreads();
+        float s = 0.f;
+        if (act) { s = b1[j];
+_Pragma("unroll 3") for (int k = 0; k < 33; ++k) s += z[k] * w1[k * 64 + j]; ha[j] = sinf(s); }
+        __syncthreads();
+        if (act) { s = b2[j];
+_Pragma("unroll 4") for (int k = 0; k < 64; ++k) s += ha[k] * w2[k * 64 + j]; hb[j] = sinf(s); }
+        __syncthreads();
+        if (act) { s = b2[64 + j];
+_Pragma("unroll 4") for (int k = 0; k < 64; ++k) s += hb[k] * w2[64 * 64 + k * 64 + j]; h3[(size_t)t * 64 + j] = sinf(s); }
+        __syncthreads();
+    }
+}
+DI void p_hy_filt(const VB& V, const float* __restrict__ h3, const float* __restrict__ w3, const float* __restrict__ decay, const float* __restrict__ fbias, bf16_t* __restrict__ G, int L) {
+    float (*tile)[65] = (float (*)[65])V.lds;
+    const int ntm = 2 * L / 64, ntd = DM / 64, tx = V.vtid & 63, ty = V.vtid >> 6, nun = ntm * ntd * 2;
+    VB_LOOP(u, nun) {
+        const bool act = u < nun; const int m0 = (u % ntm) * 64, d0 = ((u / ntm) % ntd) * 64, o = u / (ntm * ntd);
+        if (act) {
+            const int d = d0 + tx; const float dec = fabsf(decay[o * DM + d]); const float fb = fbias[o * DM + d];
+            for (int mm = ty; mm < 64; mm += 4) {
+                const int m = m0 + mm, lag = L - m; float val = 0.f;
+                if (m != 0) {
+                    const int t = lag >= 0 ? lag : -lag, dir = lag >= 0 ? 0 : 1; const int col = o * 2 * DM + dir * DM + d;
+                    float s = 0.f;
+                    for (int k = 0; k < 64; ++k) s += h3[(size_t)t * 64 + k] * w3[(size_t)k * 4 * DM + col];
+                    val = s * (expf(-((float)t / (float)L) * dec) + 0.05f);
+                    if (lag == 0) val += fb;
+                }
+                tile[mm][tx] = val;
+            }
+        }
+        __syncthreads();
+        if (act) for (int dd = ty; dd < 64; dd += 4) G[((size_t)o * DM + d0 + dd) * (2 * L) + m0 + tx] = f2bf(tile[tx][dd]);
+        __syncthreads();
+    }
+}
+DI const float* row_ptr(const float* h, const float* x, const float* ctx, int r) { return x ? (r < T_LAT ? x + (size_t)r * DM : ctx + (size_t)(r - T_LAT) * DM) : h + (size_t)r * DM; }
+DI void p_normmod(const VB& V, const float* __restrict__ h, const float* __restrict__ x0, const float* __restrict__ ctx0, const float* __restrict__ g, const float* __restrict__ adaL, int sh_off, int sc_off, bf16_t* __restrict__ a, int nrows) {
+    const int lane = V.vtid & 63;
+    for (int r = V.vb * 4 + (V.vtid >> 6); r < nrows; r += V.nvb * 4) {
+        const int bi = r < T_LAT ? r / SEQ : 8;
+        const float* x = row_ptr(h, x0, ctx0, r); const float* sh = adaL + (size_t)bi * NMOD * DM + sh_off; const float* sc = adaL + (size_t)bi * NMOD * DM + sc_off;
+        float4 v[8]; float ss = 0.f;
+#pragma unroll
+        for (int i = 0; i < 8; ++i) { v[i] = *(const float4*)(x + i * 256 + lane * 4); ss += v[i].x * v[i].x + v[i].y * v[i].y + v[i].z * v[i].z + v[i].w * v[i].w; }
+        ss = wave_sum(ss); const float inv = rsqrtf(ss / (float)DM + 1e-6f);
+#pragma unroll
+        for (int i = 0; i < 8; ++i) { const int c = i * 256 + lane * 4; const float4 gg = *(const float4*)(g + c), s1 = *(const float4*)(sc + c), s0 = *(const float4*)(sh + c);
+            u32x2 o; o.x = f2bf(v[i].x * inv * gg.x * (1.f + s1.x) + s0.x) | ((unsigned)f2bf(v[i].y * inv * gg.y * (1.f + s1.y) + s0.y) << 16);
+            o.y = f2bf(v[i].z * inv * gg.z * (1.f + s1.z) + s0.z) | ((unsigned)f2bf(v[i].w * inv * gg.w * (1.f + s1.w) + s0.w) << 16);
+            *(u32x2*)(a + (size_t)r * DM + c) = o; }
+    }
+}
+DI void p_final(const VB& V, const float* __restrict__ h, const float* __restrict__ g, float* __restrict__ out) {
+    const int lane = V.vtid & 63;
+    for (int r = V.vb * 4 + (V.vtid >> 6); r < T_LAT; r += V.nvb * 4) {
+        const float* x = h + (size_t)r * DM; float4 v[8]; float ss = 0.f;
+#pragma unroll
+        for (int i = 0; i < 8; ++i) { v[i] = *(const float4*)(x + i * 256 + lane * 4); ss += v[i].x * v[i].x + v[i].y * v[i].y + v[i].z * v[i].z + v[i].w * v[i].w; }
+        ss = wave_sum(ss); const float inv = rsqrtf(ss / (float)DM + 1e-6f);
+#pragma unroll
+        for (int i = 0; i < 8; ++i) { const int c = i * 256 + lane * 4; const float4 gg = *(const float4*)(g + c);
+            *(float4*)(out + (size_t)r * DM + c) = make_float4(v[i].x * inv * gg.x, v[i].y * inv * gg.y, v[i].z * inv * gg.z, v[i].w * inv * gg.w); }
+    }
+}
+
+template <class Epi> DI void p_gemm_simple(const VB& V, const bf16_t* __restrict__ A, const bf16_t* __restrict__ Bt, int M, int N, int K, const Epi& E) {
+    const int lane = V.vtid & 63, w = V.vtid >> 6, fr = lane & 15, fq = lane >> 4; const int ntn = N / 64, nun = ntn * (M / 64);
+    for (int u = V.vb; u < nun; u += V.nvb) {
+        const int row0 = (u / ntn) * 64 + w * 16, col0 = (u % ntn) * 64;
+        f32x4 acc[4];
+#pragma unroll
+        for (int i = 0; i < 4; ++i) acc[i] = (f32x4){0.f, 0.f, 0.f, 0.f};
+        const bf16_t* ap = A + (size_t)(row0 + fr) * K + fq * 8;
+        const bf16_t* bp = Bt + (size_t)(col0 + fr) * K + fq * 8;
+        for (int k = 0; k < K; k += 32) {
+            const bf16x8 a = *(const bf16x8*)(ap + k);
+#pragma unroll
+            for (int i = 0; i < 4; ++i) { const bf16x8 b = *(const bf16x8*)(bp + (size_t)i * 16 * K + k); acc[i] = __builtin_amdgcn_mfma_f32_16x16x32_bf16(a, b, acc[i], 0, 0, 0); }
+        }
+#pragma unroll
+        for (int j = 0; j < 4; ++j) E(row0 + fq * 4 + j, col0 + fr, acc[0][j], acc[1][j], acc[2][j], acc[3][j]);
+    }
 }
 struct EpiQKV {
     bf16_t* Q; bf16_t* Kb; bf16_t* Vt; const float2* rope;
@@ -188,8 +266,7 @@
         if (c < 2560) {
             if (r < T_LAT) {
                 const int t = r % SEQ, ri = t >> 6, ci = t & 63;
-                const int G = (c & 127) >> 5;
-                const int j = c & 15;
+                const int G = (c & 127) >> 5; const int j = c & 15;
                 {   const int f = (G & 1) * 16 + j; const float2 cs = rope[((G >> 1) ? ci : ri) * 32 + f];
                     const float lo = v0, hi = v1; v0 = lo * cs.x - hi * cs.y; v1 = hi * cs.x + lo * cs.y; }
                 {   const int G2 = G + 1; const int f = (G2 & 1) * 16 + j; const float2 cs = rope[((G2 >> 1) ? ci : ri) * 32 + f];
@@ -204,209 +281,275 @@
     }
 };
 struct EpiRes {
-    const float* base; float* hout; const float* adaL; int g_off; int pad_;
+    const float* h; const float* x0; const float* ctx0; float* hout; const float* adaL; int g_off;
     DI void operator()(int r, int c, float v0, float v1, float v2, float v3) const {
-        const int bi = r < T_LAT ? r / SEQ : 8; const float* g = adaL + (size_t)bi * NMOD * DM + g_off + c; const size_t o = (size_t)r * DM + c;
-        hout[o] = base[o] + g[0] * v0; hout[o + 16] = base[o + 16] + g[16] * v1; hout[o + 32] = base[o + 32] + g[32] * v2; hout[o + 48] = base[o + 48] + g[48] * v3;
+        const int bi = r < T_LAT ? r / SEQ : 8; const float* g = adaL + (size_t)bi * NMOD * DM + g_off + c; const float* b = row_ptr(h, x0, ctx0, r) + c; float* o = hout + (size_t)r * DM + c;
+        o[0] = b[0] + g[0] * v0; o[16] = b[16] + g[16] * v1; o[32] = b[32] + g[32] * v2; o[48] = b[48] + g[48] * v3;
     }
 };
-struct EpiBf {
-    bf16_t* O; int ldc; int pad_;
-    DI void operator()(int r, int c, float v0, float v1, float v2, float v3) const { bf16_t* d = O + (size_t)r * ldc + c; d[0] = f2bf(v0); d[16] = f2bf(v1); d[32] = f2bf(v2); d[48] = f2bf(v3); }
+struct EpiBf { bf16_t* O; int ldc;
+    DI void operator()(int r, int c, float v0, float v1, float v2, float v3) const { bf16_t* d = O + (size_t)r * ldc + c; d[0] = f2bf(v0); d[16] = f2bf(v1); d[32] = f2bf(v2); d[48] = f2bf(v3); } };
+struct EpiBfT { bf16_t* O; int ldr;
+    DI void operator()(int r, int c, float v0, float v1, float v2, float v3) const { O[(size_t)c * ldr + r] = f2bf(v0); O[(size_t)(c + 16) * ldr + r] = f2bf(v1); O[(size_t)(c + 32) * ldr + r] = f2bf(v2); O[(size_t)(c + 48) * ldr + r] = f2bf(v3); } };
+
+DI void p_attn_naive(const VB& V, const bf16_t* __restrict__ Q, const bf16_t* __restrict__ Kb, const bf16_t* __restrict__ Vt, const float* __restrict__ sink, bf16_t* __restrict__ O, int nrows) {
+    float (*qs)[128] = (float (*)[128])V.lds; float (*ps)[520] = (float (*)[520])(V.lds + 4 * 128 * 4);
+    const int w = V.vtid >> 6, lane = V.vtid & 63; const int nun = nrows * NKVH;
+    VB_LOOP(u, nun) {
+        const bool act = u < nun; const int r = act ? u / NKVH : 0, kvh = u % NKVH, hq = kvh * 4 + w;
+        int lo, nwin, cbase;
+        if (r < T_LAT) { const int b = r / SEQ, t = r % SEQ; const int tlo = t - 128 < 0 ? 0 : t - 128, thi = t + 128 > SEQ - 1 ? SEQ - 1 : t + 128; lo = b * SEQ + tlo; nwin = thi - tlo + 1; cbase = T_LAT + b * CTX; }
+        else { const int b = (r - T_LAT) / CTX; lo = 0; nwin = 0; cbase = T_LAT + b * CTX; }
+        const int nk = nwin + CTX;
+        qs[w][lane] = bf2f(Q[(size_t)r * DM + hq * 128 + lane]); qs[w][lane + 64] = bf2f(Q[(size_t)r * DM + hq * 128 + 64 + lane]);
+        __syncthreads();
+        const float scale = 0.08838834764831845f;
+        float mx = -3.0e38f;
+        for (int kk = lane; kk < nk; kk += 64) {
+            const int kr = kk < nwin ? lo + kk : cbase + (kk - nwin);
+            const bf16_t* kp = Kb + (size_t)kr * 512 + kvh * 128; float s = 0.f;
+            for (int d8 = 0; d8 < 16; ++d8) { const bf16x8 kv = *(const bf16x8*)(kp + d8 * 8);
+#pragma unroll
+                for (int j = 0; j < 8; ++j) s += qs[w][d8 * 8 + j] * bf2f((bf16_t)kv[j]); }
+            s *= scale; ps[w][kk] = s; mx = fmaxf(mx, s);
+        }
+        const float sk = sink[hq];
+        mx = fmaxf(wave_max(mx), sk);
+        float sum = 0.f;
+        for (int kk = lane; kk < nk; kk += 64) { const float p = expf(ps[w][kk] - mx); ps[w][kk] = p; sum += p; }
+        sum = wave_sum(sum) + expf(sk - mx);
+        __syncthreads();
+        const float inv = 1.0f / sum;
+        if (act) {
+#pragma unroll
+            for (int dd = 0; dd < 2; ++dd) {
+                const int d = lane + 64 * dd; const bf16_t* vp = Vt + (size_t)(kvh * 128 + d) * T_ALL; float acc = 0.f;
+                for (int kk = 0; kk < nwin; ++kk) acc += ps[w][kk] * bf2f(vp[lo + kk]);
+                for (int kk = 0; kk < CTX; ++kk) acc += ps[w][nwin + kk] * bf2f(vp[cbase + kk]);
+                O[(size_t)r * DM + hq * 128 + d] = f2bf(acc * inv);
+            }
+        }
+        __syncthreads();
+    }
+}
+
+template <int L> DI void p_hyena_naive(const VB& V, const bf16_t* __restrict__ Ut, const float* __restrict__ cw, const float* __restrict__ cb, const bf16_t* __restrict__ G, bf16_t* __restrict__ Y, int tok0) {
+    float* sv = (float*)V.lds; float* sx1 = sv + L; float* sx2 = sx1 + L; float* g0 = sx2 + L; float* g1 = g0 + 2 * L;
+    const int tid = V.vtid; constexpr int NO = L / 256; const int nun = DM * NB;
+    VB_LOOP(u, nun) {
+        const bool act = u < nun; const int d = act ? u % DM : 0, b = act ? u / DM : 0; const int base = tok0 + b * L;
+        for (int part = 0; part < 3; ++part) {
+            const int ch = part * DM + d; const bf16_t* uu = Ut + (size_t)ch * T_ALL + base; const float w0 = cw[ch], w1 = cw[3 * DM + ch], w2 = cw[6 * DM + ch], bb = cb[ch];
+            float* dst = part == 0 ? sv : (part == 1 ? sx1 : sx2);
+            for (int t = tid; t < L; t += 256) { const float xm = t > 0 ? bf2f(uu[t - 1]) : 0.f, x0 = bf2f(uu[t]), xp = t < L - 1 ? bf2f(uu[t + 1]) : 0.f; dst[t] = bb + w0 * xm + w1 * x0 + w2 * xp; }
+        }
+        for (int m = tid; m < 2 * L; m += 256) { g0[m] = bf2f(G[((size_t)0 * DM + d) * (2 * L) + m]); g1[m] = bf2f(G[((size_t)1 * DM + d) * (2 * L) + m]); }
+        __syncthreads();
+        float acc[NO];
+#pragma unroll
+        for (int i = 0; i < NO; ++i) acc[i] = 0.f;
+        for (int s = 0; s < L; ++s) { const float zv = sv[s];
+#pragma unroll
+            for (int i = 0; i < NO; ++i) acc[i] += g0[L - (tid + 256 * i) + s] * zv; }
+        __syncthreads();
+#pragma unroll
+        for (int i = 0; i < NO; ++i) { const int t = tid + 256 * i; sv[t] = bf2f(f2bf(sx1[t] * acc[i])); acc[i] = 0.f; }
+        __syncthreads();
+        for (int s = 0; s < L; ++s) { const float zv = sv[s];
+#pragma unroll
+            for (int i = 0; i < NO; ++i) acc[i] += g1[L - (tid + 256 * i) + s] * zv; }
+        if (act) {
+#pragma unroll
+            for (int i = 0; i < NO; ++i) { const int t = tid + 256 * i; Y[(size_t)(base + t) * DM + d] = f2bf(sx2[t] * acc[i]); }
+        }
+        __syncthreads();
+    }
+}
+
+DI void p_peer_topk_naive(const VB& V, const bf16_t* __restrict__ qb, const float* __restrict__ keys1, const float* __restrict__ keys2, int* __restrict__ idx, float* __restrict__ gate, int nrows) {
+    float* qs = (float*)V.lds; float (*sc)[128] = (float (*)[128])(qs + 2048); float (*tv)[16] = (float (*)[16])(qs + 4096); int (*ti)[16] = (int (*)[16])(qs + 4096 + 256); float (*cand)[256] = (float (*)[256])(qs + 4096 + 512);
+    const int tid = V.vtid;
+    VB_LOOP(r, nrows) {
+        const bool act = r < nrows; const int rr = act ? r : 0;
+        for (int i = tid; i < 2048; i += 256) qs[i] = bf2f(qb[(size_t)rr * DM + i]);
+        __syncthreads();
+        for (int e = tid; e < 2048; e += 256) {
+            const int list = e >> 7, key = e & 127, h = list >> 1, half = list & 1;
+            const float* kp = (half ? keys2 : keys1) + ((size_t)h * 128 + key) * 128; const float* qp = qs + h * 256 + half * 128; float s = 0.f;
+            for (int d = 0; d < 128; ++d) s += qp[d] * kp[d];
+            sc[list][key] = s;
+        }
+        __syncthreads();
+        if (tid < 16) {
+            for (int k = 0; k < 16; ++k) { float best = -3.0e38f; int bi = 0;
+                for (int j = 0; j < 128; ++j) { const float v = sc[tid][j]; if (v > best) { best = v; bi = j; } }
+                tv[tid][k] = best; ti[tid][k] = bi; sc[tid][bi] = -3.0e38f; }
+        }
+        __syncthreads();
+        for (int e = tid; e < 2048; e += 256) { const int h = e >> 8, p = e & 255; cand[h][p] = tv[2 * h][p >> 4] + tv[2 * h + 1][p & 15]; }
+        __syncthreads();
+        if (tid < 8 && act) {
+            float ts[16]; int tp[16];
+            float mx = 0.f, sum = 0.f;
+#pragma unroll
+            for (int k = 0; k < 16; ++k) { float best = -3.0e38f; int bp = 0;
+                for (int j = 0; j < 256; ++j) { const float v = cand[tid][j]; if (v > best) { best = v; bp = j; } }
+                ts[k] = best; tp[k] = bp; cand[tid][bp] = -3.0e38f; if (k == 0) mx = best; }
+#pragma unroll
+            for (int k = 0; k < 16; ++k) { ts[k] = expf(ts[k] - mx); sum += ts[k]; }
+#pragma unroll
+            for (int k = 0; k < 16; ++k) { const int p = tp[k]; idx[(size_t)r * 128 + tid * 16 + k] = ti[2 * tid][p >> 4] * 128 + ti[2 * tid + 1][p & 15]; gate[(size_t)r * 128 + tid * 16 + k] = ts[k] / sum; }
+        }
+        __syncthreads();
+    }
+}
+DI void p_peer_gather_naive(const VB& V, const bf16_t* __restrict__ a, const int* __restrict__ idx, const float* __restrict__ gate, const float* __restrict__ ut, const float* __restrict__ vt,
+                            const float* __restrict__ adaL, int g_off, float* __restrict__ hio, int nrows) {
+    const int lane = V.vtid & 63;
+    for (int r = V.vb * 4 + (V.vtid >> 6); r < nrows; r += V.nvb * 4) {
+        const int bi = r < T_LAT ? r / SEQ : 8;
+        float x[32], acc[32];
+#pragma unroll
+        for (int c = 0; c < 4; ++c) { const bf16x8 v = *(const bf16x8*)(a + (size_t)r * DM + c * 512 + lane * 8);
+#pragma unroll
+            for (int j = 0; j < 8; ++j) { x[c * 8 + j] = bf2f((bf16_t)v[j]); acc[c * 8 + j] = 0.f; } }
+        for (int e = 0; e < 128; ++e) {
+            const int id = idx[(size_t)r * 128 + e]; const float gt = gate[(size_t)r * 128 + e];
+            const float* up = ut + (size_t)id * DM; const float* vp = vt + (size_t)id * DM; float s = 0.f;
+#pragma unroll
+            for (int c = 0; c < 4; ++c) { const float4 u0 = *(const float4*)(up + c * 512 + lane * 8), u1 = *(const float4*)(up + c * 512 + lane * 8 + 4);
+                s += x[c * 8 + 0] * u0.x + x[c * 8 + 1] * u0.y + x[c * 8 + 2] * u0.z + x[c * 8 + 3] * u0.w + x[c * 8 + 4] * u1.x + x[c * 8 + 5] * u1.y + x[c * 8 + 6] * u1.z + x[c * 8 + 7] * u1.w; }
+            s = wave_sum(s);
+            const float wgt = gt * (0.5f * s * (1.0f + erff(s * 0.70710678118654752f)));
+#pragma unroll
+            for (int c = 0; c < 4; ++c) { const float4 v0 = *(const float4*)(vp + c * 512 + lane * 8), v1 = *(const float4*)(vp + c * 512 + lane * 8 + 4);
+                acc[c * 8 + 0] += wgt * v0.x; acc[c * 8 + 1] += wgt * v0.y; acc[c * 8 + 2] += wgt * v0.z; acc[c * 8 + 3] += wgt * v0.w; acc[c * 8 + 4] += wgt * v1.x; acc[c * 8 + 5] += wgt * v1.y; acc[c * 8 + 6] += wgt * v1.z; acc[c * 8 + 7] += wgt * v1.w; }
+        }
+        const float* g2 = adaL + (size_t)bi * NMOD * DM + g_off; float* hp = hio + (size_t)r * DM;
+#pragma unroll
+        for (int c = 0; c < 4; ++c)
+#pragma unroll
+            for (int j = 0; j < 8; ++j) { const int col = c * 512 + lane * 8 + j; hp[col] += g2[col] * acc[c * 8 + j]; }
+    }
+}
+
+struct Params {
+    const float* in[28]; float* out; unsigned char* ws;
 };
-struct EpiBfT {
-    bf16_t* O; int ldr; int pad_;
-    DI void operator()(int r, int c, float v0, float v1, float v2, float v3) const { O[(size_t)c * ldr + r] = f2bf(v0); O[(size_t)(c + 16) * ldr + r] = f2bf(v1); O[(size_t)(c + 32) * ldr + r] = f2bf(v2); O[(size_t)(c + 48) * ldr + r] = f2bf(v3); }
+constexpr int LDS_BYTES = 147456;
+constexpr int LDS_HALF = 65536;
+
+struct Ctx {
+    const float* x; const float* ctx; const float* norm_mix_g; const float* norm_ffn_g; const float* attn_sink; const float* hy_conv_w; const float* hy_conv_b;
+    const float* peer_keys1; const float* peer_keys2; const float* peer_u; const float* peer_v;
+    float* ada; float2* rope; float* h; bf16_t* a; bf16_t* q; bf16_t* kb; bf16_t* vt; bf16_t* o; bf16_t* ut; int* idx; float* gate;
+    bf16_t* wqkv; bf16_t* wo; bf16_t* win; bf16_t* wout; bf16_t* wq; bf16_t* filt; bf16_t* filtc;
 };
-
-__global__ __launch_bounds__(256) void k_attn_naive(const bf16_t* __restrict__ Q, const bf16_t* __restrict__ Kb, const bf16_t* __restrict__ Vt, const float* __restrict__ sink, bf16_t* __restrict__ O, int row0) {
-    __shared__ float qs[4][128]; __shared__ float ps[4][520];
-    const int r = row0 + blockIdx.x, kvh = blockIdx.y, w = threadIdx.x >> 6, lane = threadIdx.x & 63, hq = kvh * 4 + w;
-    int lo, nwin, cbase;
-    if (r < T_LAT) { const int b = r / SEQ, t = r % SEQ; const int tlo = t - 128 < 0 ? 0 : t - 128, thi = t + 128 > SEQ - 1 ? SEQ - 1 : t + 128; lo = b * SEQ + tlo; nwin = thi - tlo + 1; cbase = T_LAT + b * CTX; }
-    else { const int b = (r - T_LAT) / CTX; lo = 0; nwin = 0; cbase = T_LAT + b * CTX; }
-    const int nk = nwin + CTX;
-    qs[w][lane] = bf2f(Q[(size_t)r * DM + hq * 128 + lane]); qs[w][lane + 64] = bf2f(Q[(size_t)r * DM + hq * 128 + 64 + lane]);
+template <int I> DI void run_layer(const VB& V, const XcdBarrier& bar, const Ctx& C) {
+    constexpr bool is_attn = (I % 2) == 0, ctx_upd = I < 2; constexpr int j = I / 2;
+    const float* adaL = C.ada + (size_t)I * 9 * NMOD * DM;
+    constexpr int rows_a = I <= 2 ? T_ALL : T_LAT;
+    constexpr int rows_u = ctx_upd ? T_ALL : T_LAT;
+    const float* x0 = I == 0 ? C.x : nullptr; const float* ctx0 = I == 0 ? C.ctx : nullptr;
+    p_normmod(V, C.h, x0, ctx0, C.norm_mix_g + I * DM, adaL, 0, DM, C.a, rows_a);
+    xcd_barrier(bar);
+    if constexpr (is_attn) {
+        EpiQKV e1{C.q, C.kb, C.vt, C.rope};
+        p_gemm_simple(V, C.a, C.wqkv + (size_t)j * QKVW * DM, T_ALL, QKVW, DM, e1);
+        xcd_barrier(bar);
+        p_attn_naive(V, C.q, C.kb, C.vt, C.attn_sink + j * NQH, C.o, rows_u);
+        xcd_barrier(bar);
+        EpiRes e2{C.h, x0, ctx0, C.h, adaL, 2 * DM};
+        p_gemm_simple(V, C.o, C.wo + (size_t)j * DM * DM, rows_u, DM, DM, e2);
+    } else {
+        EpiBfT e1{C.ut, T_ALL};
+        p_gemm_simple(V, C.a, C.win + (size_t)j * 3 * DM * DM, rows_u, 3 * DM, DM, e1);
+        xcd_barrier(bar);
+        p_hyena_naive<SEQ>(V, C.ut, C.hy_conv_w + (size_t)j * 9 * DM, C.hy_conv_b + (size_t)j * 3 * DM, C.filt + (size_t)j * 2 * DM * 4096, C.o, 0);
+        if constexpr (ctx_upd) p_hyena_naive<CTX>(V, C.ut, C.hy_conv_w + (size_t)j * 9 * DM, C.hy_conv_b + (size_t)j * 3 * DM, C.filtc, C.o, T_LAT);
+        xcd_barrier(bar);
+        EpiRes e2{C.h, nullptr, nullptr, C.h, adaL, 2 * DM};
+        p_gemm_simple(V, C.o, C.wout + (size_t)j * DM * DM, rows_u, DM, DM, e2);
+    }
+    xcd_barrier(bar);
+    p_normmod(V, C.h, nullptr, nullptr, C.norm_ffn_g + I * DM, adaL, 3 * DM, 4 * DM, C.a, rows_u);
+    xcd_barrier(bar);
+    EpiBf e3{C.q, DM};
+    p_gemm_simple(V, C.a, C.wq + (size_t)I * DM * DM, rows_u, DM, DM, e3);
+    xcd_barrier(bar);
+    p_peer_topk_naive(V, C.q, C.peer_keys1 + (size_t)I * 8 * 128 * 128, C.peer_keys2 + (size_t)I * 8 * 128 * 128, C.idx, C.gate, rows_u);
+    xcd_barrier(bar);
+    p_peer_gather_naive(V, C.a, C.idx, C.gate, C.peer_u + (size_t)I * NEXP * DM, C.peer_v + (size_t)I * NEXP * DM, adaL, 5 * DM, C.h, rows_u);
+    xcd_barrier(bar);
+}
+
+__global__ void __launch_bounds__(512, 2) mega_fwd(Params P) {
+    extern __shared__ __attribute__((aligned(16))) unsigned char lds[];
+    volatile LAS unsigned* xbw = (volatile LAS unsigned*)(LAS unsigned char*)(lds + 2 * LDS_HALF);
+    if (threadIdx.x < 4) xbw[threadIdx.x] = 0u;
     __syncthreads();
-    const float scale = 0.08838834764831845f;
-    float mx = -3.0e38f;
-    for (int kk = lane; kk < nk; kk += 64) {
-        const int kr = kk < nwin ? lo + kk : cbase + (kk - nwin);
-        const bf16_t* kp = Kb + (size_t)kr * 512 + kvh * 128; float s = 0.f;
-        for (int d8 = 0; d8 < 16; ++d8) { const bf16x8 kv = *(const bf16x8*)(kp + d8 * 8);
-#pragma unroll
-            for (int j = 0; j < 8; ++j) s += qs[w][d8 * 8 + j] * bf2f((bf16_t)kv[j]); }
-        s *= scale; ps[w][kk] = s; mx = fmaxf(mx, s);
-    }
-    const float sk = sink[hq];
-    mx = fmaxf(wave_max(mx), sk);
-    float sum = 0.f;
-    for (int kk = lane; kk < nk; kk += 64) { const float p = expf(ps[w][kk] - mx); ps[w][kk] = p; sum += p; }
-    sum = wave_sum(sum) + expf(sk - mx);
-    __syncthreads();
-    const float inv = 1.0f / sum;
-#pragma unroll
-    for (int dd = 0; dd < 2; ++dd) {
-        const int d = lane + 64 * dd; const bf16_t* vp = Vt + (size_t)(kvh * 128 + d) * T_ALL; float acc = 0.f;
-        for (int kk = 0; kk < nwin; ++kk) acc += ps[w][kk] * bf2f(vp[lo + kk]);
-        for (int kk = 0; kk < CTX; ++kk) acc += ps[w][nwin + kk] * bf2f(vp[cbase + kk]);
-        O[(size_t)r * DM + hq * 128 + d] = f2bf(acc * inv);
-    }
-}
-
-template <int L> __global__ __launch_bounds__(256) void k_hyena_naive(const bf16_t* __restrict__ Ut, const float* __restrict__ cw, const float* __restrict__ cb, const bf16_t* __restrict__ G, bf16_t* __restrict__ Y, int tok0) {
-    __shared__ float sv[L], sx1[L], sx2[L]; __shared__ float g0[2 * L], g1[2 * L];
-    const int d = blockIdx.x, b = blockIdx.y, tid = threadIdx.x; const int base = tok0 + b * L;
-    for (int part = 0; part < 3; ++part) {
-        const int ch = part * DM + d; const bf16_t* u = Ut + (size_t)ch * T_ALL + base; const float w0 = cw[ch], w1 = cw[3 * DM + ch], w2 = cw[6 * DM + ch], bb = cb[ch];
-        float* dst = part == 0 ? sv : (part == 1 ? sx1 : sx2);
-        for (int t = tid; t < L; t += 256) { const float xm = t > 0 ? bf2f(u[t - 1]) : 0.f, x0 = bf2f(u[t]), xp = t < L - 1 ? bf2f(u[t + 1]) : 0.f; dst[t] = bb + w0 * xm + w1 * x0 + w2 * xp; }
-    }
-    for (int m = tid; m < 2 * L; m += 256) { g0[m] = bf2f(G[((size_t)0 * DM + d) * (2 * L) + m]); g1[m] = bf2f(G[((size_t)1 * DM + d) * (2 * L) + m]); }
-    __syncthreads();
-    constexpr int NO = L / 256;
-    float acc[NO];
-#pragma unroll
-    for (int i = 0; i < NO; ++i) acc[i] = 0.f;
-    for (int s = 0; s < L; ++s) { const float zv = sv[s];
-#pragma unroll
-        for (int i = 0; i < NO; ++i) acc[i] += g0[L - (tid + 256 * i) + s] * zv; }
-    __syncthreads();
-#pragma unroll
-    for (int i = 0; i < NO; ++i) { const int t = tid + 256 * i; sv[t] = bf2f(f2bf(sx1[t] * acc[i])); acc[i] = 0.f; }
-    __syncthreads();
-    for (int s = 0; s < L; ++s) { const float zv = sv[s];
-#pragma unroll
-        for (int i = 0; i < NO; ++i) acc[i] += g1[L - (tid + 256 * i) + s] * zv; }
-#pragma unroll
-    for (int i = 0; i < NO; ++i) { const int t = tid + 256 * i; Y[(size_t)(base + t) * DM + d] = f2bf(sx2[t] * acc[i]); }
-}
-
-__global__ __launch_bounds__(256) void k_peer_topk_naive(const bf16_t* __restrict__ qb, const float* __restrict__ keys1, const float* __restrict__ keys2, int* __restrict__ idx, float* __restrict__ gate, int row0) {
-    __shared__ float qs[2048]; __shared__ float sc[16][128]; __shared__ float tv[16][16]; __shared__ int ti[16][16]; __shared__ float cand[8][256];
-    const int r = row0 + blockIdx.x, tid = threadIdx.x;
-    for (int i = tid; i < 2048; i += 256) qs[i] = bf2f(qb[(size_t)r * DM + i]);
-    __syncthreads();
-    for (int e = tid; e < 2048; e += 256) {
-        const int list = e >> 7, key = e & 127, h = list >> 1, half = list & 1;
-        const float* kp = (half ? keys2 : keys1) + ((size_t)h * 128 + key) * 128; const float* qp = qs + h * 256 + half * 128; float s = 0.f;
-        for (int d = 0; d < 128; ++d) s += qp[d] * kp[d];
-        sc[list][key] = s;
-    }
-    __syncthreads();
-    if (tid < 16) {
-        for (int k = 0; k < 16; ++k) { float best = -3.0e38f; int bi = 0;
-            for (int j = 0; j < 128; ++j) { const float v = sc[tid][j]; if (v > best) { best = v; bi = j; } }
-            tv[tid][k] = best; ti[tid][k] = bi; sc[tid][bi] = -3.0e38f; }
-    }
-    __syncthreads();
-    for (int e = tid; e < 2048; e += 256) { const int h = e >> 8, p = e & 255; cand[h][p] = tv[2 * h][p >> 4] + tv[2 * h + 1][p & 15]; }
-    __syncthreads();
-    if (tid < 8) {
-        float ts[16]; int tp[16];
-        float mx = 0.f, sum = 0.f;
-#pragma unroll
-        for (int k = 0; k < 16; ++k) { float best = -3.0e38f; int bp = 0;
-            for (int j = 0; j < 256; ++j) { const float v = cand[tid][j]; if (v > best) { best = v; bp = j; } }
-            ts[k] = best; tp[k] = bp; cand[tid][bp] = -3.0e38f; if (k == 0) mx = best; }
-#pragma unroll
-        for (int k = 0; k < 16; ++k) { ts[k] = expf(ts[k] - mx); sum += ts[k]; }
-#pragma unroll
-        for (int k = 0; k < 16; ++k) { const int p = tp[k]; idx[(size_t)r * 128 + tid * 16 + k] = ti[2 * tid][p >> 4] * 128 + ti[2 * tid + 1][p & 15]; gate[(size_t)r * 128 + tid * 16 + k] = ts[k] / sum; }
-    }
-}
-__global__ __launch_bounds__(256) void k_peer_gather_naive(const bf16_t* __restrict__ a, const int* __restrict__ idx, const float* __restrict__ gate, const float* __restrict__ ut, const float* __restrict__ vt,
-                                                           const float* __restrict__ adaL, int g_off, float* __restrict__ hio, int row0, int nrows) {
-    const int wid = (blockIdx.x * blockDim.x + threadIdx.x) >> 6, lane = threadIdx.x & 63;
-    if (wid >= nrows) return;
-    const int r = row0 + wid; const int bi = r < T_LAT ? r / SEQ : 8;
-    float x[32], acc[32];
-#pragma unroll
-    for (int c = 0; c < 4; ++c) { const bf16x8 v = *(const bf16x8*)(a + (size_t)r * DM + c * 512 + lane * 8);
-#pragma unroll
-        for (int j = 0; j < 8; ++j) { x[c * 8 + j] = bf2f((bf16_t)v[j]); acc[c * 8 + j] = 0.f; } }
-    for (int e = 0; e < 128; ++e) {
-        const int id = idx[(size_t)r * 128 + e]; const float gt = gate[(size_t)r * 128 + e];
-        const float* up = ut + (size_t)id * DM; const float* vp = vt + (size_t)id * DM; float s = 0.f;
-#pragma unroll
-        for (int c = 0; c < 4; ++c) { const float4 u0 = *(const float4*)(up + c * 512 + lane * 8), u1 = *(const float4*)(up + c * 512 + lane * 8 + 4);
-            s += x[c * 8 + 0] * u0.x + x[c * 8 + 1] * u0.y + x[c * 8 + 2] * u0.z + x[c * 8 + 3] * u0.w + x[c * 8 + 4] * u1.x + x[c * 8 + 5] * u1.y + x[c * 8 + 6] * u1.z + x[c * 8 + 7] * u1.w; }
-        s = wave_sum(s);
-        const float wgt = gt * (0.5f * s * (1.0f + erff(s * 0.70710678118654752f)));
-#pragma unroll
-        for (int c = 0; c < 4; ++c) { const float4 v0 = *(const float4*)(vp + c * 512 + lane * 8), v1 = *(const float4*)(vp + c * 512 + lane * 8 + 4);
-            acc[c * 8 + 0] += wgt * v0.x; acc[c * 8 + 1] += wgt * v0.y; acc[c * 8 + 2] += wgt * v0.z; acc[c * 8 + 3] += wgt * v0.w; acc[c * 8 + 4] += wgt * v1.x; acc[c * 8 + 5] += wgt * v1.y; acc[c * 8 + 6] += wgt * v1.z; acc[c * 8 + 7] += wgt * v1.w; }
-    }
-    const float* g2 = adaL + (size_t)bi * NMOD * DM + g_off; float* hp = hio + (size_t)r * DM;
-#pragma unroll
-    for (int c = 0; c < 4; ++c)
-#pragma unroll
-        for (int j = 0; j < 8; ++j) { const int col = c * 512 + lane * 8 + j; hp[col] += g2[col] * acc[c * 8 + j]; }
+    unsigned char* ws = P.ws;
+    XcdBarrier bar = xcd_barrier_post((unsigned*)(ws + W.bar), xbw);
+    VB V; V.vb = blockIdx.x * 2 + (threadIdx.x >> 8); V.nvb = gridDim.x * 2; V.vtid = threadIdx.x & 255; V.lds = lds + (threadIdx.x >> 8) * LDS_HALF;
+
+    const float* c = P.in[1]; const float* c_ctx = P.in[3];
+    const float* ada_w = P.in[4]; const float* ada_b = P.in[5];
+    const float* final_g = P.in[8]; const float* attn_w_qkv = P.in[9]; const float* attn_w_o = P.in[10];
+    const float* hy_w_in = P.in[12]; const float* hy_f_w1 = P.in[15];
+    const float* hy_f_b1 = P.in[16]; const float* hy_f_w2 = P.in[17]; const float* hy_f_b2 = P.in[18]; const float* hy_f_w3 = P.in[19];
+    const float* hy_decay = P.in[20]; const float* hy_fbias = P.in[21]; const float* hy_w_out = P.in[22]; const float* peer_w_q = P.in[23];
+    float* cond = (float*)(ws + W.cond); float* h3 = (float*)(ws + W.h3);
+    Ctx C;
+    C.x = P.in[0]; C.ctx = P.in[2]; C.norm_mix_g = P.in[6]; C.norm_ffn_g = P.in[7]; C.attn_sink = P.in[11]; C.hy_conv_w = P.in[13]; C.hy_conv_b = P.in[14];
+    C.peer_keys1 = P.in[24]; C.peer_keys2 = P.in[25]; C.peer_u = P.in[26]; C.peer_v = P.in[27];
+    C.ada = (float*)(ws + W.ada); C.rope = (float2*)(ws + W.rope); C.h = (float*)(ws + W.h);
+    C.a = (bf16_t*)(ws + W.a); C.q = (bf16_t*)(ws + W.q); C.kb = (bf16_t*)(ws + W.k); C.vt = (bf16_t*)(ws + W.vt); C.o = (bf16_t*)(ws + W.o);
+    C.ut = (bf16_t*)(ws + W.ut); C.idx = (int*)(ws + W.idx); C.gate = (float*)(ws + W.gate);
+    C.wqkv = (bf16_t*)(ws + W.wqkv); C.wo = (bf16_t*)(ws + W.wo); C.win = (bf16_t*)(ws + W.win); C.wout = (bf16_t*)(ws + W.wout); C.wq = (bf16_t*)(ws + W.wq);
+    C.filt = (bf16_t*)(ws + W.filt); C.filtc = (bf16_t*)(ws + W.filtc);
+
+    p_cond(V, c, c_ctx, cond);
+    p_rope(V, C.rope);
+    for (int j = 0; j < 2; ++j) {
+        p_wt(V, attn_w_qkv + (size_t)j * DM * QKVW, C.wqkv + (size_t)j * QKVW * DM, DM, QKVW, 2560);
+        p_wt(V, attn_w_o + (size_t)j * DM * DM, C.wo + (size_t)j * DM * DM, DM, DM, 0);
+        p_wt(V, hy_w_in + (size_t)j * DM * 3 * DM, C.win + (size_t)j * 3 * DM * DM, DM, 3 * DM, 0);
+        p_wt(V, hy_w_out + (size_t)j * DM * DM, C.wout + (size_t)j * DM * DM, DM, DM, 0);
+        float* h3l = h3 + (size_t)j * (SEQ + CTX) * 64;
+        p_hy_h3(V, hy_f_w1 + j * 33 * 64, hy_f_b1 + j * 64, hy_f_w2 + j * 2 * 64 * 64, hy_f_b2 + j * 2 * 64, h3l, SEQ);
+        if (j == 0) p_hy_h3(V, hy_f_w1, hy_f_b1, hy_f_w2, hy_f_b2, h3l + SEQ * 64, CTX);
+    }
+    for (int i = 0; i < 4; ++i) p_wt(V, peer_w_q + (size_t)i * DM * DM, C.wq + (size_t)i * DM * DM, DM, DM, 0);
+    xcd_barrier(bar);
+    p_ada(V, cond, ada_w, ada_b, C.ada);
+    for (int j = 0; j < 2; ++j) {
+        float* h3l = h3 + (size_t)j * (SEQ + CTX) * 64;
+        p_hy_filt(V, h3l, hy_f_w3 + (size_t)j * 64 * 4 * DM, hy_decay + j * 2 * DM, hy_fbias + j * 2 * DM, C.filt + (size_t)j * 2 * DM * 4096, SEQ);
+        if (j == 0) p_hy_filt(V, h3l + SEQ * 64, hy_f_w3, hy_decay, hy_fbias, C.filtc, CTX);
+    }
+    xcd_barrier(bar);
+    run_layer<0>(V, bar, C);
+    run_layer<1>(V, bar, C);
+    run_layer<2>(V, bar, C);
+    run_layer<3>(V, bar, C);
+    p_final(V, C.h, final_g, P.out);
 }
 
 extern "C" void kernel_launch(void* const* d_in, const int* in_sizes, int n_in, void* d_out, int out_size, void* d_ws, size_t ws_size, hipStream_t stream) {
-    static WS w = make_ws();
-    if (ws_size < w.end) { fprintf(stderr, "kernel_launch: workspace too small: %zu < %zu\n", ws_size, w.end); return; }
-    unsigned char* ws = (unsigned char*)d_ws;
-    const float* x = (const float*)d_in[0]; const float* c = (const float*)d_in[1]; const float* ctx = (const float*)d_in[2]; const float* c_ctx = (const float*)d_in[3];
-    const float* ada_w = (const float*)d_in[4]; const float* ada_b = (const float*)d_in[5]; const float* norm_mix_g = (const float*)d_in[6]; const float* norm_ffn_g = (const float*)d_in[7];
-    const float* final_g = (const float*)d_in[8]; const float* attn_w_qkv = (const float*)d_in[9]; const float* attn_w_o = (const float*)d_in[10]; const float* attn_sink = (const float*)d_in[11];
-    const float* hy_w_in = (const float*)d_in[12]; const float* hy_conv_w = (const float*)d_in[13]; const float* hy_conv_b = (const float*)d_in[14]; const float* hy_f_w1 = (const float*)d_in[15];
-    const float* hy_f_b1 = (const float*)d_in[16]; const float* hy_f_w2 = (const float*)d_in[17]; const float* hy_f_b2 = (const float*)d_in[18]; const float* hy_f_w3 = (const float*)d_in[19];
-    const float* hy_decay = (const float*)d_in[20]; const float* hy_fbias = (const float*)d_in[21]; const float* hy_w_out = (const float*)d_in[22]; const float* peer_w_q = (const float*)d_in[23];
-    const float* peer_keys1 = (const float*)d_in[24]; const float* peer_keys2 = (const float*)d_in[25]; const float* peer_u = (const float*)d_in[26]; const float* peer_v = (const float*)d_in[27];
-    float* out = (float*)d_out;
-    float* cond = (float*)(ws + w.cond); float* ada = (float*)(ws + w.ada); float2* rope = (float2*)(ws + w.rope); float* h = (float*)(ws + w.h);
-    bf16_t* a = (bf16_t*)(ws + w.a); bf16_t* q = (bf16_t*)(ws + w.q); bf16_t* kb = (bf16_t*)(ws + w.k); bf16_t* vt = (bf16_t*)(ws + w.vt); bf16_t* o = (bf16_t*)(ws + w.o);
-    bf16_t* ut = (bf16_t*)(ws + w.ut); int* idx = (int*)(ws + w.idx); float* gate = (float*)(ws + w.gate);
-    bf16_t* wqkv = (bf16_t*)(ws + w.wqkv); bf16_t* wo = (bf16_t*)(ws + w.wo); bf16_t* win = (bf16_t*)(ws + w.win); bf16_t* wout = (bf16_t*)(ws + w.wout); bf16_t* wq = (bf16_t*)(ws + w.wq);
-    bf16_t* filt = (bf16_t*)(ws + w.filt); bf16_t* filtc = (bf16_t*)(ws + w.filtc); float* h3 = (float*)(ws + w.h3);
-
-    k_cond<<<(9 * DM + 255) / 256, 256, 0, stream>>>(c, c_ctx, cond);
-    k_ada<<<4 * NMOD * DM / 256, 256, 0, stream>>>(cond, ada_w, ada_b, ada);
-    k_rope<<<8, 256, 0, stream>>>(rope);
-    for (int j = 0; j < 2; ++j) {
-        k_wt<<<dim3(QKVW / 64, DM / 64), 256, 0, stream>>>(attn_w_qkv + (size_t)j * DM * QKVW, wqkv + (size_t)j * QKVW * DM, DM, QKVW, 2560);
-        k_wt<<<dim3(DM / 64, DM / 64), 256, 0, stream>>>(attn_w_o + (size_t)j * DM * DM, wo + (size_t)j * DM * DM, DM, DM, 0);
-        k_wt<<<dim3(3 * DM / 64, DM / 64), 256, 0, stream>>>(hy_w_in + (size_t)j * DM * 3 * DM, win + (size_t)j * 3 * DM * DM, DM, 3 * DM, 0);
-        k_wt<<<dim3(DM / 64, DM / 64), 256, 0, stream>>>(hy_w_out + (size_t)j * DM * DM, wout + (size_t)j * DM * DM, DM, DM, 0);
-        float* h3l = h3 + (size_t)j * (SEQ + CTX) * 64;
-        k_hy_h3<<<SEQ, 64, 0, stream>>>(hy_f_w1 + j * 33 * 64, hy_f_b1 + j * 64, hy_f_w2 + j * 2 * 64 * 64, hy_f_b2 + j * 2 * 64, h3l, SEQ);
-        k_hy_filt<<<dim3(2 * SEQ / 64, DM / 64, 2), 256, 0, stream>>>(h3l, hy_f_w3 + (size_t)j * 64 * 4 * DM, hy_decay + j * 2 * DM, hy_fbias + j * 2 * DM, filt + (size_t)j * 2 * DM * 4096, SEQ);
-        if (j == 0) {
-            k_hy_h3<<<CTX, 64, 0, stream>>>(hy_f_w1, hy_f_b1, hy_f_w2, hy_f_b2, h3l + SEQ * 64, CTX);
-            k_hy_filt<<<dim3(2 * CTX / 64, DM / 64, 2), 256, 0, stream>>>(h3l + SEQ * 64, hy_f_w3, hy_decay, hy_fbias, filtc, CTX);
-        }
-    }
-    for (int i = 0; i < 4; ++i) k_wt<<<dim3(DM / 64, DM / 64), 256, 0, stream>>>(peer_w_q + (size_t)i * DM * DM, wq + (size_t)i * DM * DM, DM, DM, 0);
-    (void)hipMemcpyAsync(h, x, (size_t)T_LAT * DM * 4, hipMemcpyDeviceToDevice, stream);
-    (void)hipMemcpyAsync(h + (size_t)T_LAT * DM, ctx, (size_t)T_CTX * DM * 4, hipMemcpyDeviceToDevice, stream);
-
-    for (int i = 0; i < 4; ++i) {
-        const bool is_attn = (i % 2) == 0, ctx_upd = i < 2; const int j = i / 2;
-        const float* adaL = ada + (size_t)i * 9 * NMOD * DM;
-        const int rows_a = i <= 2 ? T_ALL : T_LAT;
-        const int rows_u = ctx_upd ? T_ALL : T_LAT;
-        k_normmod<<<rows_a / 4, 256, 0, stream>>>(h, norm_mix_g + i * DM, adaL, 0, DM, a, 0, rows_a);
-        if (is_attn) {
-            EpiQKV e1{q, kb, vt, rope};
-            k_gemm_simple<EpiQKV><<<dim3(QKVW / 64, T_ALL / 64), 256, 0, stream>>>(a, wqkv + (size_t)j * QKVW * DM, T_ALL, QKVW, DM, e1);
-            k_attn_naive<<<dim3(rows_u, NKVH), 256, 0, stream>>>(q, kb, vt, attn_sink + j * NQH, o, 0);
-            EpiRes e2{h, h, adaL, 2 * DM, 0};
-            k_gemm_simple<EpiRes><<<dim3(DM / 64, rows_u / 64), 256, 0, stream>>>(o, wo + (size_t)j * DM * DM, rows_u, DM, DM, e2);
-        } else {
-            EpiBfT e1{ut, T_ALL, 0};
-            k_gemm_simple<EpiBfT><<<dim3(3 * DM / 64, rows_u / 64), 256, 0, stream>>>(a, win + (size_t)j * 3 * DM * DM, rows_u, 3 * DM, DM, e1);
-            k_hyena_naive<SEQ><<<dim3(DM, NB), 256, 0, stream>>>(ut, hy_conv_w + (size_t)j * 9 * DM, hy_conv_b + (size_t)j * 3 * DM, filt + (size_t)j * 2 * DM * 4096, o, 0);
-            if (ctx_upd) k_hyena_naive<CTX><<<dim3(DM, NB), 256, 0, stream>>>(ut, hy_conv_w + (size_t)j * 9 * DM, hy_conv_b + (size_t)j * 3 * DM, filtc, o, T_LAT);
-            EpiRes e2{h, h, adaL, 2 * DM, 0};
-            k_gemm_simple<EpiRes><<<dim3(DM / 64, rows_u / 64), 256, 0, stream>>>(o, wout + (size_t)j * DM * DM, rows_u, DM, DM, e2);
-        }
-        k_normmod<<<rows_u / 4, 256, 0, stream>>>(h, norm_ffn_g + i * DM, adaL, 3 * DM, 4 * DM, a, 0, rows_u);
-        EpiBf e3{q, DM, 0};
-        k_gemm_simple<EpiBf><<<dim3(DM / 64, rows_u / 64), 256, 0, stream>>>(a, wq + (size_t)i * DM * DM, rows_u, DM, DM, e3);
-        k_peer_topk_naive<<<rows_u, 256, 0, stream>>>(q, peer_keys1 + (size_t)i * 8 * 128 * 128, peer_keys2 + (size_t)i * 8 * 128 * 128, idx, gate, 0);
-        k_peer_gather_naive<<<rows_u / 4, 256, 0, stream>>>(a, idx, gate, peer_u + (size_t)i * NEXP * DM, peer_v + (size_t)i * NEXP * DM, adaL, 5 * DM, h, 0, rows_u);
-    }
-    k_final<<<T_LAT / 4, 256, 0, stream>>>(h, final_g, out);
-}
+    static int grid = 0;
+    if (grid == 0) {
+        if (n_in != 28 || ws_size < W.end) { fprintf(stderr, "kernel_launch: bad inputs / workspace too small: %zu < %zu\n", ws_size, W.end); grid = -1; return; }
+        int dev = 0, cus = 0, per_cu = 0;
+        if (hipGetDevice(&dev) != hipSuccess || hipDeviceGetAttribute(&cus, hipDeviceAttributeMultiprocessorCount, dev) != hipSuccess) { grid = -1; return; }
+        if (hipFuncSetAttribute((const void*)mega_fwd, hipFuncAttributeMaxDynamicSharedMemorySize, LDS_BYTES) != hipSuccess) { fprintf(stderr, "kernel_launch: hipFuncSetAttribute failed\n"); grid = -1; return; }
+        if (hipOccupancyMaxActiveBlocksPerMultiprocessor(&per_cu, (const void*)mega_fwd, 512, LDS_BYTES) != hipSuccess || per_cu < 1) fprintf(stderr, "kernel_launch: occupancy query says %d\n", per_cu);
+        (void)hipGetLastError();
+        grid = cus;
+    }
+    if (grid < 0) return;
+    (void)hipMemsetAsync((unsigned char*)d_ws + W.bar, 0, 64 * 1024, stream);
+    Params P{};
+    for (int i = 0; i < 28; ++i) P.in[i] = (const float*)d_in[i];
+    P.out = (float*)d_out; P.ws = (unsigned char*)d_ws;
+    hipLaunchKernelGGL(mega_fwd, dim3(grid), dim3(512), LDS_BYTES, stream, P);
+}
```
